# Optimization experiments

Hardware: AMD Instinct MI355X
Metric: run time of the kernel (lower is better)

## Reference

```python
"""Hybrid autoregressive decoder trunk, DEPTH layers, pre-RMSNorm residual blocks.

Even layers: one combined input projection feeds two parallel head groups,
  HGRN2 gated linear recurrence with state expansion (4 heads) and
  RetNet multi-scale retention (4 heads). Both run in chunkwise-recurrent form.
  Their head outputs are concatenated into one output projection.
Odd layers: native sparse attention (NSA) with compressed-block, selected-block
  top-k (gathered) and sliding-window branches, each with its own K/V, mixed by
  sigmoid gates, ALiBi distance penalty on every branch.
Every layer: SwiGLU FFN. Final RMSNorm.

Input x: (BATCH, SEQ, D_MODEL) float32. Output: (BATCH, SEQ, D_MODEL).
"""
import jax, jax.numpy as jnp
from jax import lax
import numpy as np

D_MODEL = 1024
BATCH = 4
SEQ = 8192
DEPTH = 2

HGRN_HEADS = 4
HGRN_DK = D_MODEL // (2 * HGRN_HEADS)
HGRN_DV = D_MODEL // (2 * HGRN_HEADS)
RET_HEADS = 4
RET_DK = D_MODEL // (2 * RET_HEADS)
RET_DV = D_MODEL // (2 * RET_HEADS)
LIN_CHUNK = 64
EVEN_COLS = [HGRN_HEADS * HGRN_DK, HGRN_HEADS * HGRN_DK, HGRN_HEADS * HGRN_DV, HGRN_HEADS * HGRN_DV,
             RET_HEADS * RET_DK, RET_HEADS * RET_DK, RET_HEADS * RET_DV, RET_HEADS * RET_DV]
EVEN_MIX_OUT = HGRN_HEADS * HGRN_DV + RET_HEADS * RET_DV

NSA_HD = 64
NSA_HEADS = D_MODEL // NSA_HD
NSA_KV_GROUPS = 2
CMP_BLOCK = 32
CMP_STRIDE = 16
SLC_BLOCK = 64
SLC_TOPN = 16
WINDOW = 512
Q_BLOCK = 128
KVW = NSA_KV_GROUPS * NSA_HD
ODD_COLS = [NSA_HEADS * NSA_HD, KVW, KVW, KVW, KVW, KVW, KVW, 3 * NSA_HEADS]

FFN_HIDDEN = ((8 * D_MODEL // 3 + 255) // 256) * 256
N_EVEN = (DEPTH + 1) // 2
N_ODD = DEPTH // 2
RMS_EPS = 1e-6
NEG_INF = -1e30
FORCE_SCORE = 1e9


def rmsnorm(x, g):
    xf = x.astype(jnp.float32)
    y = xf * lax.rsqrt(jnp.mean(xf * xf, axis=-1, keepdims=True) + RMS_EPS)
    return (y * g.astype(jnp.float32)).astype(x.dtype)


def split_cols(a, sizes):
    return jnp.split(a, np.cumsum(sizes)[:-1].tolist(), axis=-1)


def to_chunks(a, c):
    b, t, h, d = a.shape
    return a.reshape(b, t // c, c, h, d).transpose(1, 0, 3, 2, 4)


def from_chunks(a):
    n, b, h, c, d = a.shape
    return a.transpose(1, 0, 3, 2, 4).reshape(b, n * c, h, d)


def hgrn2_chunked(q, k, v, log_f):
    """S_t = diag(f_t) S_{t-1} + k_t v_t^T, o_t = S_t^T q_t; q,k,log_f [B,T,H,dk], v [B,T,H,dv]."""
    b_, t_, h_, dk = q.shape
    dv = v.shape[-1]
    c = LIN_CHUNK
    causal = jnp.tril(jnp.ones((c, c), dtype=bool))[:, :, None]

    def step(state, inp):
        qi, ki, vi, gi = inp
        cum = jnp.cumsum(gi, axis=2)
        diff = cum[:, :, :, None, :] - cum[:, :, None, :, :]
        decay = jnp.exp(jnp.where(causal, diff, NEG_INF))
        attn = jnp.einsum('bhid,bhjd,bhijd->bhij', qi, ki, decay)
        out = jnp.einsum('bhij,bhjv->bhiv', attn, vi) + jnp.einsum('bhid,bhdv->bhiv', qi * jnp.exp(cum), state)
        last = cum[:, :, -1:, :]
        state = jnp.exp(last[:, :, 0, :])[..., None] * state + jnp.einsum('bhjd,bhjv->bhdv', ki * jnp.exp(last - cum), vi)
        return state, out

    s0 = jnp.zeros((b_, h_, dk, dv), jnp.float32)
    xs = tuple(to_chunks(a.astype(jnp.float32), c) for a in (q, k, v, log_f))
    _, o = lax.scan(step, s0, xs)
    return from_chunks(o)


def retention_chunked(q, k, v, log_gamma):
    """RetNet chunkwise retention with per-head scalar decay gamma_h; q,k [B,T,H,dk], v [B,T,H,dv]."""
    b_, t_, h_, dk = q.shape
    dv = v.shape[-1]
    c = LIN_CHUNK
    pos = jnp.arange(c, dtype=jnp.float32)
    rel = pos[:, None] - pos[None, :]
    decay = jnp.where(rel[None] >= 0, jnp.exp(jnp.maximum(rel, 0.0)[None] * log_gamma[:, None, None]), 0.0)
    q_decay = jnp.exp((pos + 1.0)[None, :] * log_gamma[:, None])[..., None]
    k_decay = jnp.exp((c - 1.0 - pos)[None, :] * log_gamma[:, None])[..., None]
    chunk_decay = jnp.exp(c * log_gamma)[:, None, None]

    def step(state, inp):
        qi, ki, vi = inp
        attn = jnp.einsum('bhid,bhjd->bhij', qi, ki) * decay
        out = jnp.einsum('bhij,bhjv->bhiv', attn, vi) + jnp.einsum('bhid,bhdv->bhiv', qi * q_decay, state)
        state = chunk_decay * state + jnp.einsum('bhjd,bhjv->bhdv', ki * k_decay, vi)
        return state, out

    s0 = jnp.zeros((b_, h_, dk, dv), jnp.float32)
    xs = tuple(to_chunks(a.astype(jnp.float32), c) for a in (q, k, v))
    _, o = lax.scan(step, s0, xs)
    return from_chunks(o)


def even_mixer(h, w_in, lower_bound, hgrn_norm, ret_norm, w_out):
    b_, t_, _ = h.shape
    hq, hf, hi, hg, rq, rk, rv, rg = split_cols(h @ w_in, EVEN_COLS)
    heads = lambda a, n: a.reshape(b_, t_, n, -1)
    f = lower_bound + (1.0 - lower_bound) * jax.nn.sigmoid(hf.astype(jnp.float32))
    o_h = hgrn2_chunked(heads(jax.nn.silu(hq), HGRN_HEADS), heads(1.0 - f, HGRN_HEADS),
                        heads(hi, HGRN_HEADS), heads(jnp.log(f), HGRN_HEADS))
    o_h = rmsnorm(o_h, hgrn_norm) * jax.nn.silu(heads(hg, HGRN_HEADS).astype(jnp.float32))
    log_gamma = jnp.log(1.0 - jnp.exp2(-5.0 - jnp.arange(RET_HEADS, dtype=jnp.float32)))
    o_r = retention_chunked(heads(rq, RET_HEADS), heads(rk, RET_HEADS) * (RET_DK ** -0.5),
                            heads(rv, RET_HEADS), log_gamma)
    o_r = rmsnorm(o_r, ret_norm) * jax.nn.silu(heads(rg, RET_HEADS).astype(jnp.float32))
    o = jnp.concatenate([o_h.reshape(b_, t_, -1), o_r.reshape(b_, t_, -1)], axis=-1)
    return o.astype(h.dtype) @ w_out


def alibi_slopes(n):
    return jnp.exp2(-8.0 * jnp.arange(1, n + 1, dtype=jnp.float32) / n)


def compress_blocks(k, pos_emb, w1, w2):
    """k [B,T,G,d] -> [B,NC,G,d]; block i covers positions [i*STRIDE, i*STRIDE + CMP_BLOCK)."""
    b_, t_, g_, d = k.shape
    r = CMP_BLOCK // CMP_STRIDE
    ch = k.reshape(b_, t_ // CMP_STRIDE, CMP_STRIDE, g_, d)
    nc = t_ // CMP_STRIDE - r + 1
    blocks = jnp.concatenate([ch[:, j:j + nc] for j in range(r)], axis=2)
    blocks = blocks + pos_emb[None, None, :, None, :]
    flat = blocks.transpose(0, 1, 3, 2, 4).reshape(b_, nc, g_, CMP_BLOCK * d)
    return jax.nn.silu(flat @ w1) @ w2


def cmp_to_slc_overlap(nc, ns):
    c0 = jnp.arange(nc) * CMP_STRIDE
    s0 = jnp.arange(ns) * SLC_BLOCK
    lo = jnp.maximum(c0[:, None], s0[None, :])
    hi = jnp.minimum(c0[:, None] + CMP_BLOCK, s0[None, :] + SLC_BLOCK)
    return (jnp.maximum(hi - lo, 0) / CMP_BLOCK).astype(jnp.float32)


def odd_mixer(h, w_in, cmp_pos_k, cmp_pos_v, cmp_w1_k, cmp_w2_k, cmp_w1_v, cmp_w2_v, w_out):
    b_, t_, _ = h.shape
    H, G, d = NSA_HEADS, NSA_KV_GROUPS, NSA_HD
    R = H // G
    q, kc, vc, ks, vs, kw, vw, gl = split_cols(h @ w_in, ODD_COLS)
    q = q.reshape(b_, t_, H, d) * (d ** -0.5)
    kvh = lambda a: a.reshape(b_, t_, G, d)
    k_cmp = compress_blocks(kvh(kc), cmp_pos_k, cmp_w1_k, cmp_w2_k)
    v_cmp = compress_blocks(kvh(vc), cmp_pos_v, cmp_w1_v, cmp_w2_v)
    nc = k_cmp.shape[1]
    ns = t_ // SLC_BLOCK
    n_sel = min(SLC_TOPN, ns)
    overlap = cmp_to_slc_overlap(nc, ns)
    c_end = jnp.arange(nc) * CMP_STRIDE + CMP_BLOCK - 1
    k_sb = kvh(ks).reshape(b_, ns, SLC_BLOCK, G, d).transpose(0, 3, 1, 2, 4)
    v_sb = kvh(vs).reshape(b_, ns, SLC_BLOCK, G, d).transpose(0, 3, 1, 2, 4)
    kw_pad = jnp.pad(kvh(kw), ((0, 0), (WINDOW, 0), (0, 0), (0, 0)))
    vw_pad = jnp.pad(kvh(vw), ((0, 0), (WINDOW, 0), (0, 0), (0, 0)))
    slopes = alibi_slopes(H).reshape(G, R)
    gates = jax.nn.sigmoid(gl.astype(jnp.float32)).reshape(b_, t_, H, 3)
    gather = jax.vmap(jax.vmap(lambda tbl, ix: tbl[ix]))
    nq = t_ // Q_BLOCK
    f32 = jnp.float32

    def block(args):
        n, qb, gb = args
        qg = qb.reshape(b_, Q_BLOCK, G, R, d)
        t = n * Q_BLOCK + jnp.arange(Q_BLOCK)
        s_c = jnp.einsum('bqgrd,bcgd->bgrqc', qg, k_cmp, preferred_element_type=f32)
        dist_c = (t[:, None] - c_end[None, :]).astype(f32)
        valid_c = dist_c >= 0
        s_c = jnp.where(valid_c, s_c - slopes[None, :, :, None, None] * dist_c, NEG_INF)
        p_c = jax.nn.softmax(s_c, axis=-1) * valid_c
        o_c = jnp.einsum('bgrqc,bcgd->bqgrd', p_c, v_cmp.astype(f32))
        p_slc = jnp.einsum('bgrqc,cj->bgqj', p_c, overlap)
        qblk = t // SLC_BLOCK
        js = jnp.arange(ns)
        forced = (js[None, :] == 0) | (js[None, :] == qblk[:, None]) | (js[None, :] == qblk[:, None] - 1)
        allowed = js[None, :] <= qblk[:, None]
        score = jnp.where(forced, FORCE_SCORE, jnp.where(allowed, p_slc, NEG_INF))
        _, idx = lax.top_k(score, n_sel)
        kg = gather(k_sb, idx)
        vg = gather(v_sb, idx)
        s_s = jnp.einsum('bqgrd,bgqnld->bgrqnl', qg, kg, preferred_element_type=f32)
        spos = idx[..., None] * SLC_BLOCK + jnp.arange(SLC_BLOCK)
        dist_s = (t[None, None, :, None, None] - spos).astype(f32)[:, :, None]
        s_s = jnp.where(dist_s >= 0, s_s - slopes[None, :, :, None, None, None] * dist_s, NEG_INF)
        p_s = jax.nn.softmax(s_s.reshape(b_, G, R, Q_BLOCK, -1), axis=-1).reshape(s_s.shape)
        o_s = jnp.einsum('bgrqnl,bgqnld->bqgrd', p_s, vg.astype(f32))
        kwb = lax.dynamic_slice_in_dim(kw_pad, n * Q_BLOCK, WINDOW + Q_BLOCK, axis=1)
        vwb = lax.dynamic_slice_in_dim(vw_pad, n * Q_BLOCK, WINDOW + Q_BLOCK, axis=1)
        wpos = n * Q_BLOCK - WINDOW + jnp.arange(WINDOW + Q_BLOCK)
        dist_w = t[:, None] - wpos[None, :]
        valid_w = (dist_w >= 0) & (dist_w < WINDOW) & (wpos[None, :] >= 0)
        s_w = jnp.einsum('bqgrd,bkgd->bgrqk', qg, kwb, preferred_element_type=f32)
        s_w = jnp.where(valid_w, s_w - slopes[None, :, :, None, None] * dist_w.astype(f32), NEG_INF)
        p_w = jax.nn.softmax(s_w, axis=-1)
        o_w = jnp.einsum('bgrqk,bkgd->bqgrd', p_w, vwb.astype(f32))
        g5 = gb.reshape(b_, Q_BLOCK, G, R, 3)
        o = g5[..., 0:1] * o_c + g5[..., 1:2] * o_s + g5[..., 2:3] * o_w
        return o.reshape(b_, Q_BLOCK, H * d)

    qblocks = q.reshape(b_, nq, Q_BLOCK, H, d).transpose(1, 0, 2, 3, 4)
    gblocks = gates.reshape(b_, nq, Q_BLOCK, H, 3).transpose(1, 0, 2, 3, 4)
    out = lax.map(block, (jnp.arange(nq), qblocks, gblocks))
    out = out.transpose(1, 0, 2, 3).reshape(b_, t_, H * d)
    return out.astype(h.dtype) @ w_out


def swiglu(h, w_gate_up, w_down):
    g, u = jnp.split(h @ w_gate_up, 2, axis=-1)
    return (jax.nn.silu(g) * u) @ w_down


def setup_inputs(seed: int = 0) -> dict:
    key = jax.random.key(seed)
    ks = jax.random.split(key, 20)
    f32 = jnp.float32
    w = lambda k, shape, fan_in: jax.random.normal(k, shape, f32) * (fan_in ** -0.5)
    gain = lambda k, shape: 1.0 + 0.02 * jax.random.normal(k, shape, f32)
    even_in = sum(EVEN_COLS)
    odd_in = sum(ODD_COLS)
    return {
        'x': jax.random.normal(ks[0], (BATCH, SEQ, D_MODEL), f32),
        'mix_norm': gain(ks[1], (DEPTH, D_MODEL)),
        'ffn_norm': gain(ks[2], (DEPTH, D_MODEL)),
        'final_norm': gain(ks[3], (D_MODEL,)),
        'even_w_in': w(ks[4], (N_EVEN, D_MODEL, even_in), D_MODEL),
        'hgrn_lower_bounds': 0.1 * jax.random.normal(ks[5], (N_EVEN + 1, HGRN_HEADS * HGRN_DK), f32),
        'hgrn_out_norm': gain(ks[6], (N_EVEN, HGRN_DV)),
        'ret_out_norm': gain(ks[7], (N_EVEN, RET_DV)),
        'even_w_out': w(ks[8], (N_EVEN, EVEN_MIX_OUT, D_MODEL), EVEN_MIX_OUT),
        'odd_w_in': w(ks[9], (N_ODD, D_MODEL, odd_in), D_MODEL),
        'cmp_pos_k': 0.1 * jax.random.normal(ks[10], (N_ODD, CMP_BLOCK, NSA_HD), f32),
        'cmp_pos_v': 0.1 * jax.random.normal(ks[11], (N_ODD, CMP_BLOCK, NSA_HD), f32),
        'cmp_w1_k': w(ks[12], (N_ODD, CMP_BLOCK * NSA_HD, NSA_HD), CMP_BLOCK * NSA_HD),
        'cmp_w2_k': w(ks[13], (N_ODD, NSA_HD, NSA_HD), NSA_HD),
        'cmp_w1_v': w(ks[14], (N_ODD, CMP_BLOCK * NSA_HD, NSA_HD), CMP_BLOCK * NSA_HD),
        'cmp_w2_v': w(ks[15], (N_ODD, NSA_HD, NSA_HD), NSA_HD),
        'odd_w_out': w(ks[16], (N_ODD, NSA_HEADS * NSA_HD, D_MODEL), NSA_HEADS * NSA_HD),
        'ffn_w_gate_up': w(ks[17], (DEPTH, D_MODEL, 2 * FFN_HIDDEN), D_MODEL),
        'ffn_w_down': w(ks[18], (DEPTH, FFN_HIDDEN, D_MODEL), FFN_HIDDEN),
    }


def reference(x, mix_norm, ffn_norm, final_norm, even_w_in, hgrn_lower_bounds, hgrn_out_norm,
              ret_out_norm, even_w_out, odd_w_in, cmp_pos_k, cmp_pos_v, cmp_w1_k, cmp_w2_k,
              cmp_w1_v, cmp_w2_v, odd_w_out, ffn_w_gate_up, ffn_w_down):
    lb_all = jnp.cumsum(jax.nn.softmax(hgrn_lower_bounds.astype(jnp.float32), axis=0), axis=0)
    h = x
    for layer in range(DEPTH):
        hn = rmsnorm(h, mix_norm[layer])
        if layer % 2 == 0:
            e = layer // 2
            h = h + even_mixer(hn, even_w_in[e], lb_all[e], hgrn_out_norm[e], ret_out_norm[e], even_w_out[e])
        else:
            o = layer // 2
            h = h + odd_mixer(hn, odd_w_in[o], cmp_pos_k[o], cmp_pos_v[o], cmp_w1_k[o], cmp_w2_k[o],
                              cmp_w1_v[o], cmp_w2_v[o], odd_w_out[o])
        h = h + swiglu(rmsnorm(h, ffn_norm[layer]), ffn_w_gate_up[layer], ffn_w_down[layer])
    return rmsnorm(h, final_norm)
```

## Files before the change

kernel.hip:

```cpp
#include <hip/hip_runtime.h>
#include <hip/hip_cooperative_groups.h>
#include <cstdio>
#include <cstdint>
namespace cg = cooperative_groups;
namespace pg8 {
#define PG8_LAS __attribute__((address_space(3)))
typedef unsigned short bf16_t;
typedef short bf16x8 __attribute__((ext_vector_type(8)));
typedef float f32x4 __attribute__((ext_vector_type(4)));
typedef unsigned u32x4 __attribute__((ext_vector_type(4)));
constexpr int BM = 256, BK = 64, HALF = 128, HTB = HALF * BK * 2  , STAGE_BYTES = 8 * HTB, NXCD = 8, WGM = 8;

__host__ __device__ __forceinline__ int lds_byte(int r, int c) { const int st = (r >> 4) * 2 + (c >> 5), rr = r & 15, cc = c & 31, ob = rr * 64 + cc * 2; return st * 1024 + (ob ^ (((ob >> 9) & 1) << 5)); }
__host__ __device__ __forceinline__ void stage_rc(int b, int& R, int& C) { const int st = b / 1024, sb = b % 1024, swz = sb ^ (((sb >> 9) & 1) << 5); R = (st >> 1) * 16 + swz / 64; C = (st & 1) * 32 + (swz % 64) / 2; }
__host__ __device__ __forceinline__ int perm32(int rho) { const int n = rho >> 4, i = rho & 15; return 8 * (i >> 2) + 4 * n + (i & 3); }

struct Unit { int pm, pn; };
struct Gemm { const bf16_t* A; const bf16_t* Bt; int M, N, K; };

struct StaticOrder {
    int nM, nN, nwg, G, c;
    __host__ __device__ void init(int M, int N, int G_, int c_) { nM = M / BM; nN = N / BM; nwg = nM * nN; G = G_; c = c_; }
    __host__ __device__ bool next(int i, Unit& u) const {
        const long L = (long)i * G + c; if (L >= nwg) return false;
        int wgid = (int)L; { const int q = nwg / NXCD, r = nwg % NXCD, xcd = wgid % NXCD, off = wgid / NXCD; wgid = (xcd < r ? xcd * (q + 1) : r * (q + 1) + (xcd - r) * q) + off; }
        const int nig = WGM * nN, gid = wgid / nig, fm = gid * WGM, gsz = (nM - fm) < WGM ? (nM - fm) : WGM;
        u.pm = fm + ((wgid % nig) % gsz); u.pn = (wgid % nig) / gsz; return true;
    }
    __device__ __forceinline__ void a_ready(const Unit&) const {}
    __device__ __forceinline__ void done(const Unit&) const {}
};

__device__ __forceinline__ unsigned cvt_pk_bf16(float lo, float hi) { unsigned r; asm volatile("v_cvt_pk_bf16_f32 %0, %1, %2" : "=v"(r) : "v"(lo), "v"(hi)); return r; }
template <class Epi, class Sched, bool ALIGN_EPI = false, bool SP2 = false>
__device__ __forceinline__ void gemm_phase(PG8_LAS unsigned char* lds, const Gemm g, const Sched& S, const Epi& E) {
    const int tid = threadIdx.x, wid = __builtin_amdgcn_readfirstlane(tid >> 6), lane = tid & 63, wr = wid >> 2, wc = wid & 3, fr = lane & 15, fq = lane >> 4;
    const int K = g.K, nt = K / BK;
    unsigned voffA[2], voffB[2];
#pragma unroll
    for (int i = 0; i < 2; ++i) { int R, C; stage_rc(tid * 16 + i * 8192, R, C); const int Rb = Epi::PERM ? ((R & ~31) + perm32(R & 31)) : R;
        voffA[i] = (unsigned)(R * K + C) * 2u; voffB[i] = (unsigned)(Rb * K + C) * 2u; }
    const size_t kstep = (size_t)(BK * 2);
    const size_t hstep = (size_t)HALF * K * 2;
    const size_t tstep = 2 * hstep;
    const unsigned ldsw = (unsigned)wid * 1024u;
    const int aoff = lds_byte(wr * 64 + fr, fq * 8), boff = lds_byte(wc * 32 + fr, fq * 8);
#define PG8_SA(b, h) (((b) * 2 + (h)) * HTB)
#define PG8_SB(b, h) ((4 + (b) * 2 + (h)) * HTB)
#define PG8_STAGE(bufoff, gbase, voff) do { _Pragma("unroll") for (int _i = 0; _i < 2; ++_i) \
        __builtin_amdgcn_global_load_lds((const unsigned*)((const char*)(gbase) + (voff)[_i]), (PG8_LAS unsigned*)(lds + (bufoff) + ldsw + _i * 8192), 16, 0, 0); } while (0)
#define PG8_LDA(dst, b, h) do { _Pragma("unroll") for (int m = 0; m < 4; ++m) _Pragma("unroll") for (int k = 0; k < 2; ++k) dst[m][k] = *(const PG8_LAS bf16x8*)(lds + PG8_SA(b, h) + aoff + m * 2048 + k * 1024); } while (0)
#define PG8_LDB(dst, b, h) do { _Pragma("unroll") for (int n = 0; n < 2; ++n) _Pragma("unroll") for (int k = 0; k < 2; ++k) dst[n][k] = *(const PG8_LAS bf16x8*)(lds + PG8_SB(b, h) + boff + n * 2048 + k * 1024); } while (0)
#define PG8_MMA(ai, bj, At, Bt) do { __builtin_amdgcn_s_setprio(1); _Pragma("unroll") for (int m = 0; m < 4; ++m) _Pragma("unroll") for (int n = 0; n < 2; ++n) _Pragma("unroll") for (int k = 0; k < 2; ++k) \
        acc[ai][bj][m][n] = __builtin_amdgcn_mfma_f32_16x16x32_bf16(Bt[n][k], At[m][k], acc[ai][bj][m][n], 0, 0, 0); __builtin_amdgcn_s_setprio(0); } while (0)
#define PG8_WAIT_V(n) asm volatile("s_waitcnt vmcnt(" #n ")" ::: "memory")
#define PG8_WAIT_L(n) asm volatile("s_waitcnt lgkmcnt(" #n ")" ::: "memory")
#define PG8_BAR __builtin_amdgcn_s_barrier()
#define PG8_SCHED __builtin_amdgcn_sched_barrier(0)
    Unit cur, nxt; int ui = 0;
    if (!S.next(0, cur)) return;
    f32x4 acc[2][2][4][2];
#pragma unroll
    for (int a = 0; a < 2; ++a)
#pragma unroll
        for (int b = 0; b < 2; ++b)
#pragma unroll
            for (int m = 0; m < 4; ++m)
#pragma unroll
                for (int n = 0; n < 2; ++n) acc[a][b][m][n] = (f32x4){0.f, 0.f, 0.f, 0.f};
    bf16x8 At[4][2], B0[2][2], B1[2][2];
    const char* cA = (const char*)g.A + (size_t)cur.pm * tstep; const char* cB = (const char*)g.Bt + (size_t)cur.pn * tstep;
    S.a_ready(cur);
    if constexpr (SP2) {
        PG8_STAGE(PG8_SB(0, 0), cB, voffB); PG8_STAGE(PG8_SB(0, 1), cB + hstep, voffB); PG8_STAGE(PG8_SA(0, 0), cA, voffA); PG8_STAGE(PG8_SA(0, 1), cA + hstep, voffA);
        if (wr == 1) PG8_BAR;
        PG8_WAIT_V(2); PG8_BAR;
        PG8_STAGE(PG8_SB(1, 0), cB + kstep, voffB); PG8_STAGE(PG8_SA(1, 0), cA + kstep, voffA); PG8_STAGE(PG8_SB(1, 1), cB + hstep + kstep, voffB);
        PG8_WAIT_V(6); PG8_BAR;
    } else {
        PG8_STAGE(PG8_SB(0, 0), cB, voffB); PG8_STAGE(PG8_SA(0, 0), cA, voffA); PG8_STAGE(PG8_SB(0, 1), cB + hstep, voffB); PG8_STAGE(PG8_SA(0, 1), cA + hstep, voffA);
        if (wr == 1) PG8_BAR;
        PG8_WAIT_V(4); PG8_BAR;
        PG8_STAGE(PG8_SB(1, 0), cB + kstep, voffB); PG8_STAGE(PG8_SA(1, 0), cA + kstep, voffA); PG8_STAGE(PG8_SB(1, 1), cB + hstep + kstep, voffB);
        PG8_WAIT_V(6); PG8_BAR;
    }
    for (;;) {
        const bool has_next = S.next(ui + 1, nxt);
        const char* nA = has_next ? (const char*)g.A + (size_t)nxt.pm * tstep : cA; const char* nB = has_next ? (const char*)g.Bt + (size_t)nxt.pn * tstep : cB;
        for (int t = 0; t < nt; t += 2) {
            const bool last = (t == nt - 2);
            const char* a1 = cA + (size_t)(t + 1) * kstep;
            const char* a2 = last ? nA : cA + (size_t)(t + 2) * kstep; const char* b2 = last ? nB : cB + (size_t)(t + 2) * kstep;
            const char* a3 = a2 + kstep; const char* b3 = b2 + kstep;
            if (last && has_next) S.a_ready(nxt);
            if constexpr (SP2) {
            PG8_LDB(B0, 0, 0); PG8_LDB(B1, 0, 1); PG8_SCHED; PG8_LDA(At, 0, 0); PG8_STAGE(PG8_SA(1, 1), a1 + hstep, voffA);
            PG8_WAIT_V(8); PG8_WAIT_L(0); PG8_BAR; PG8_MMA(0, 0, At, B0); PG8_MMA(0, 1, At, B1); PG8_BAR; PG8_SCHED;
            PG8_LDA(At, 0, 1); PG8_STAGE(PG8_SB(0, 0), b2, voffB); PG8_STAGE(PG8_SB(0, 1), b2 + hstep, voffB); PG8_STAGE(PG8_SA(0, 0), a2, voffA);
            PG8_WAIT_V(8); PG8_WAIT_L(0); PG8_BAR; PG8_MMA(1, 0, At, B0); PG8_MMA(1, 1, At, B1); PG8_BAR; PG8_SCHED;
            PG8_LDB(B0, 1, 0); PG8_LDB(B1, 1, 1); PG8_SCHED; PG8_LDA(At, 1, 0); PG8_STAGE(PG8_SA(0, 1), a2 + hstep, voffA);
            PG8_WAIT_V(8); PG8_WAIT_L(0); PG8_BAR; PG8_MMA(0, 0, At, B0); PG8_MMA(0, 1, At, B1); PG8_BAR; PG8_SCHED;
            PG8_LDA(At, 1, 1); PG8_STAGE(PG8_SB(1, 0), b3, voffB); PG8_STAGE(PG8_SB(1, 1), b3 + hstep, voffB); PG8_STAGE(PG8_SA(1, 0), a3, voffA);
            PG8_WAIT_V(8); PG8_WAIT_L(0); PG8_BAR; PG8_MMA(1, 0, At, B0); PG8_MMA(1, 1, At, B1); PG8_BAR; PG8_SCHED;
            } else {
            PG8_LDB(B0, 0, 0); PG8_SCHED; PG8_LDA(At, 0, 0); PG8_STAGE(PG8_SA(1, 1), a1 + hstep, voffA);
            PG8_WAIT_L(8); PG8_BAR; PG8_WAIT_L(0); PG8_MMA(0, 0, At, B0); PG8_BAR; PG8_SCHED;
            PG8_LDB(B1, 0, 1); PG8_STAGE(PG8_SB(0, 0), b2, voffB);
            PG8_BAR; PG8_WAIT_L(0); PG8_MMA(0, 1, At, B1); PG8_BAR;
            PG8_LDA(At, 0, 1); PG8_STAGE(PG8_SA(0, 0), a2, voffA);
            PG8_BAR; PG8_WAIT_L(0); PG8_MMA(1, 0, At, B0); PG8_BAR; PG8_SCHED;
            PG8_STAGE(PG8_SB(0, 1), b2 + hstep, voffB);
            PG8_WAIT_V(6); PG8_BAR; PG8_MMA(1, 1, At, B1); PG8_BAR;
            PG8_LDB(B0, 1, 0); PG8_SCHED; PG8_LDA(At, 1, 0); PG8_STAGE(PG8_SA(0, 1), a2 + hstep, voffA);
            PG8_WAIT_L(8); PG8_BAR; PG8_WAIT_L(0); PG8_MMA(0, 0, At, B0); PG8_BAR; PG8_SCHED;
            PG8_LDB(B1, 1, 1); PG8_STAGE(PG8_SB(1, 0), b3, voffB);
            PG8_BAR; PG8_WAIT_L(0); PG8_MMA(0, 1, At, B1); PG8_BAR;
            PG8_LDA(At, 1, 1); PG8_STAGE(PG8_SA(1, 0), a3, voffA);
            PG8_BAR; PG8_WAIT_L(0); PG8_MMA(1, 0, At, B0); PG8_BAR; PG8_SCHED;
            PG8_STAGE(PG8_SB(1, 1), b3 + hstep, voffB);
            PG8_WAIT_V(6); PG8_BAR; PG8_MMA(1, 1, At, B1); PG8_BAR;
            }
        }
        if constexpr (ALIGN_EPI) { if (wr == 0) PG8_BAR; }
        if constexpr (!Epi::AFTER_DRAIN) { E(acc, cur, wr, wc, fr, fq); S.done(cur); }
        if (!has_next) break;
#pragma unroll
        for (int a = 0; a < 2; ++a)
#pragma unroll
            for (int b = 0; b < 2; ++b)
#pragma unroll
                for (int m = 0; m < 4; ++m)
#pragma unroll
                    for (int n = 0; n < 2; ++n) acc[a][b][m][n] = (f32x4){0.f, 0.f, 0.f, 0.f};
        cur = nxt; cA = nA; cB = nB; ++ui;
        if constexpr (ALIGN_EPI) { if (wr == 1) PG8_BAR; }
    }
    PG8_WAIT_V(0);
    if constexpr (!ALIGN_EPI) { if (wr == 0) PG8_BAR; }
    PG8_BAR;
    if constexpr (Epi::AFTER_DRAIN) { E.fused(acc, cur, wr, wc, fr, fq, lds, wid, lane); S.done(cur); }
#undef PG8_SA
#undef PG8_SB
#undef PG8_STAGE
#undef PG8_LDA
#undef PG8_LDB
#undef PG8_MMA
#undef PG8_WAIT_V
#undef PG8_WAIT_L
#undef PG8_BAR
#undef PG8_SCHED
}
}
#define GAS __attribute__((address_space(1)))
#define LAS __attribute__((address_space(3)))
#define DI __device__ __forceinline__
typedef unsigned short bf16;
typedef short bf16x8 __attribute__((ext_vector_type(8)));
typedef short s16x4 __attribute__((ext_vector_type(4)));
typedef float f32x4 __attribute__((ext_vector_type(4)));
typedef float f32x2 __attribute__((ext_vector_type(2)));
typedef unsigned u32x4 __attribute__((ext_vector_type(4)));
typedef unsigned u32x2 __attribute__((ext_vector_type(2)));
typedef __bf16 bf16x2_t __attribute__((ext_vector_type(2)));
#define MFMA16(a, b, c) __builtin_amdgcn_mfma_f32_16x16x32_bf16((a), (b), (c), 0, 0, 0)

constexpr int NB = 4, T = 8192, D = 1024, M = NB * T, FF = 2816;
constexpr int EIN = 4096, OIN = 1840, OINP = 2048;
constexpr float RMS_EPS = 1e-6f, LOG2E = 1.4426950408889634f;
constexpr size_t MiB = 1u << 20;
constexpr size_t WS_EIN = 0, WS_EOUT = 8 * MiB, WS_OIN = 10 * MiB, WS_OOUT = 14 * MiB, WS_GU = 16 * MiB, WS_DN = 38 * MiB;
constexpr size_t WS_W1K = 49 * MiB, WS_W1V = WS_W1K + 256 * 1024, WS_W2K = WS_W1V + 256 * 1024, WS_W2V = WS_W2K + 8192;
constexpr size_t WS_CTL = 56 * MiB, CTL_BYTES = 16384, WS_RS = 57 * MiB;
constexpr size_t WS_DEC = 52 * MiB, WS_KCMP = 54 * MiB, WS_VCMPT = WS_KCMP + 512 * 1024;
constexpr size_t WS_Y = 64 * MiB;
constexpr size_t WS_VST = 192 * MiB, WS_VWT = 200 * MiB, WS_HB = 240 * MiB;
constexpr size_t WS_HN = 320 * MiB, WS_ST = 384 * MiB, WS_END = 512 * MiB;
constexpr size_t GU_STRIDE = (size_t)2 * FF * D, DN_STRIDE = (size_t)D * FF;
constexpr int LDS_BYTES = 147456;

DI unsigned pk2(float lo, float hi) { f32x2 v = {lo, hi}; return __builtin_bit_cast(unsigned, __builtin_convertvector(v, bf16x2_t)); }
DI bf16 f2bf(float f) { return (bf16)(pk2(f, 0.f) & 0xffffu); }
DI float bf2f(bf16 x) { return __uint_as_float(((unsigned)x) << 16); }
DI float bflo(unsigned w) { return __uint_as_float(w << 16); }
DI float bfhi(unsigned w) { return __uint_as_float(w & 0xffff0000u); }
DI float wave_sum(float v) {
#pragma unroll
    for (int o = 1; o < 64; o <<= 1) v += __shfl_xor(v, o);
    return v;
}
DI float ex2(float x) { return __builtin_amdgcn_exp2f(x); }
DI float sigmoidf_(float x) { return __builtin_amdgcn_rcpf(1.0f + __expf(-x)); }
DI float siluf_(float x) { return x * __builtin_amdgcn_rcpf(1.0f + __expf(-x)); }

DI float rowscale(const float* rs, int row, int fq) {
    const f32x4 p = *(const f32x4*)(rs + (size_t)row * 16 + 4 * fq);
    float s = (p.x + p.y) + (p.z + p.w); s += __shfl_xor(s, 16); s += __shfl_xor(s, 32);
    return rsqrtf(s * (1.f / D) + RMS_EPS);
}
struct EpiStore {
    static constexpr bool PERM = true, AFTER_DRAIN = false;
    bf16* O; int ldc; const float* rs;
    DI void operator()(const pg8::f32x4 (&acc)[2][2][4][2], const pg8::Unit& u, int wr, int wc, int fr, int fq) const {
        const int row0 = u.pm * 256 + wr * 64 + fr, col0 = u.pn * 256 + wc * 32 + 8 * fq;
#pragma unroll
        for (int ai = 0; ai < 2; ++ai)
#pragma unroll
            for (int m = 0; m < 4; ++m) { const int row = row0 + ai * 128 + m * 16; bf16* rowp = O + (size_t)row * ldc + col0;
                const float r = rs ? rowscale(rs, row, fq) : 1.f;
#pragma unroll
                for (int bj = 0; bj < 2; ++bj) { const pg8::f32x4 v0 = acc[ai][bj][m][0] * r, v1 = acc[ai][bj][m][1] * r;
                    u32x4 w; w.x = pk2(v0[0], v0[1]); w.y = pk2(v0[2], v0[3]); w.z = pk2(v1[0], v1[1]); w.w = pk2(v1[2], v1[3]);
                    *(u32x4*)(rowp + bj * 128) = w; } }
    }
};
struct EpiStoreLA {
    static constexpr bool PERM = true, AFTER_DRAIN = false;
    bf16* O;
    DI void operator()(const pg8::f32x4 (&acc)[2][2][4][2], const pg8::Unit& u, int wr, int wc, int fr, int fq) const {
        const int row0 = u.pm * 256 + wr * 64 + fr, col0 = u.pn * 256 + wc * 32 + 8 * fq;
#pragma unroll
        for (int ai = 0; ai < 2; ++ai)
#pragma unroll
            for (int m = 0; m < 4; ++m) { const int row = row0 + ai * 128 + m * 16; const int bb = row >> 13, n = (row >> 6) & 127, r = row & 63;
#pragma unroll
                for (int bj = 0; bj < 2; ++bj) { const int col = col0 + bj * 128; const int arr = (col >> 9) & 3, hh = ((col >> 11) << 2) | ((col >> 7) & 3), c = col & 127;
                    const pg8::f32x4 v0 = acc[ai][bj][m][0], v1 = acc[ai][bj][m][1];
                    u32x4 w; w.x = pk2(v0[0], v0[1]); w.y = pk2(v0[2], v0[3]); w.z = pk2(v1[0], v1[1]); w.w = pk2(v1[2], v1[3]);
                    *(u32x4*)(O + ((size_t)((((bb * 8 + hh) * 128 + n) * 4 + arr)) << 13) + r * 128 + c) = w; } }
    }
};
struct EpiSwiglu {
    static constexpr bool PERM = true, AFTER_DRAIN = false;
    bf16* O; const float* rs;
    DI void operator()(const pg8::f32x4 (&acc)[2][2][4][2], const pg8::Unit& u, int wr, int wc, int fr, int fq) const {
        const int row0 = u.pm * 256 + wr * 64 + fr, col0 = u.pn * 128 + wc * 32 + 8 * fq;
#pragma unroll
        for (int ai = 0; ai < 2; ++ai)
#pragma unroll
            for (int m = 0; m < 4; ++m) { const int row = row0 + ai * 128 + m * 16; bf16* rowp = O + (size_t)row * FF + col0;
                const float rsc = rowscale(rs, row, fq);
                float r[8];
#pragma unroll
                for (int n = 0; n < 2; ++n)
#pragma unroll
                    for (int e = 0; e < 4; ++e) { const float g = acc[ai][0][m][n][e] * rsc, up = acc[ai][1][m][n][e] * rsc; r[n * 4 + e] = g * __builtin_amdgcn_rcpf(1.0f + __expf(-g)) * up; }
                u32x4 w; w.x = pk2(r[0], r[1]); w.y = pk2(r[2], r[3]); w.z = pk2(r[4], r[5]); w.w = pk2(r[6], r[7]);
                *(u32x4*)rowp = w; }
    }
};
struct EpiResid {
    static constexpr bool PERM = false, AFTER_DRAIN = false;
    const float* base; float* out; bf16* hb; float* rs;
    DI void operator()(const pg8::f32x4 (&acc)[2][2][4][2], const pg8::Unit& u, int wr, int wc, int fr, int fq) const {
        const int row0 = u.pm * 256 + wr * 64 + fr, col0 = u.pn * 256 + wc * 32 + 4 * fq;
#pragma unroll
        for (int ai = 0; ai < 2; ++ai)
#pragma unroll
            for (int m = 0; m < 4; ++m) { const int row = row0 + ai * 128 + m * 16; const size_t off = (size_t)row * D + col0; float ss = 0.f;
#pragma unroll
                for (int bj = 0; bj < 2; ++bj)
#pragma unroll
                    for (int n = 0; n < 2; ++n) { const f32x4 bs = *(const f32x4*)(base + off + bj * 128 + n * 16); const pg8::f32x4 a = acc[ai][bj][m][n];
                        f32x4 o; o.x = bs.x + a[0]; o.y = bs.y + a[1]; o.z = bs.z + a[2]; o.w = bs.w + a[3]; *(f32x4*)(out + off + bj * 128 + n * 16) = o;
                        if (hb) { u32x2 hw; hw.x = pk2(o.x, o.y); hw.y = pk2(o.z, o.w); *(u32x2*)(hb + off + bj * 128 + n * 16) = hw; ss += (o.x * o.x + o.y * o.y) + (o.z * o.z + o.w * o.w); } }
                if (hb) { ss += __shfl_xor(ss, 16); ss += __shfl_xor(ss, 32); if (fq == 0) rs[(size_t)row * 16 + u.pn * 4 + wc] = ss; } }
    }
};

DI void transpose_item(const float* W, int K, int N, int Npad, bf16* WT, int mode, LAS float* scr, int item, int lane, const float* gk = nullptr) {
    const int nblk = Npad / 32, kb = item / nblk, nb = item % nblk, k0 = 64 * kb, n0 = 32 * nb;
    const int nl = n0 + (lane & 31);
#pragma unroll 8
    for (int i = 0; i < 32; ++i) { const int kk = 2 * i + (lane >> 5); const float gv = gk ? gk[k0 + kk] : 1.f; scr[kk * 33 + (lane & 31)] = (nl < N) ? W[(size_t)(k0 + kk) * N + nl] * gv : 0.f; }
    asm volatile("s_waitcnt lgkmcnt(0)" ::: "memory");
    const int c = lane & 7;
    int drow0 = n0;
    if (mode == 1) { drow0 = (n0 < FF) ? (256 * (n0 >> 7) + (n0 & 127)) : (256 * ((n0 - FF) >> 7) + 128 + ((n0 - FF) & 127)); }
#pragma unroll
    for (int j = 0; j < 4; ++j) { const int n = (lane >> 3) + 8 * j; const LAS float* s = scr + (8 * c) * 33 + n;
        u32x4 o; o.x = pk2(s[0 * 33], s[1 * 33]); o.y = pk2(s[2 * 33], s[3 * 33]); o.z = pk2(s[4 * 33], s[5 * 33]); o.w = pk2(s[6 * 33], s[7 * 33]);
        *(u32x4*)(WT + (size_t)(drow0 + n) * K + k0 + 8 * c) = o; }
    asm volatile("s_waitcnt lgkmcnt(0)" ::: "memory");
}
DI void norm_rows_bf16(const float* h, const float* g, bf16* out, int gw, int ngw, int lane) {
    f32x4 gv[4];
#pragma unroll
    for (int j = 0; j < 4; ++j) gv[j] = *((const f32x4*)g + lane + 64 * j);
    for (int m = gw; m < M; m += ngw) {
        const f32x4* xr = (const f32x4*)(h + (size_t)m * D) + lane; f32x4 v[4]; float s = 0.f;
#pragma unroll
        for (int j = 0; j < 4; ++j) { v[j] = xr[64 * j]; s += (v[j].x * v[j].x + v[j].y * v[j].y) + (v[j].z * v[j].z + v[j].w * v[j].w); }
        const float r = rsqrtf(wave_sum(s) * (1.f / D) + RMS_EPS);
        u32x2* o8 = (u32x2*)(out + (size_t)m * D) + lane;
#pragma unroll
        for (int j = 0; j < 4; ++j) { u32x2 w; w.x = pk2(v[j].x * r * gv[j].x, v[j].y * r * gv[j].y); w.y = pk2(v[j].z * r * gv[j].z, v[j].w * r * gv[j].w); o8[64 * j] = w; }
    }
}
DI void norm_rows_f32_inplace(float* h, const float* g, int gw, int ngw, int lane) {
    f32x4 gv[4];
#pragma unroll
    for (int j = 0; j < 4; ++j) gv[j] = *((const f32x4*)g + lane + 64 * j);
    for (int m = gw; m < M; m += ngw) {
        f32x4* xr = (f32x4*)(h + (size_t)m * D) + lane; f32x4 v[4]; float s = 0.f;
#pragma unroll
        for (int j = 0; j < 4; ++j) { v[j] = xr[64 * j]; s += (v[j].x * v[j].x + v[j].y * v[j].y) + (v[j].z * v[j].z + v[j].w * v[j].w); }
        const float r = rsqrtf(wave_sum(s) * (1.f / D) + RMS_EPS);
#pragma unroll
        for (int j = 0; j < 4; ++j) { f32x4 o; o.x = v[j].x * r * gv[j].x; o.y = v[j].y * r * gv[j].y; o.z = v[j].z * r * gv[j].z; o.w = v[j].w * r * gv[j].w; xr[64 * j] = o; }
    }
}
typedef GAS unsigned gu32;
#define XB_TMO      128
#define XB_XCNT(j)  (256  + 64 * (j))
#define XB_XSUB(j)  (1280 + 64 * (j))
#define XB_XGEN(j)  (2304 + 64 * (j))
#define XB_TOP      3328
#define XB_TOPGEN   3392
#define XCD_BAR_WORDS 3456
#define XB_SPIN_CAP (1u << 18)

__device__ __forceinline__ unsigned xb_ld(unsigned* p)              { return __hip_atomic_load(p, __ATOMIC_RELAXED, __HIP_MEMORY_SCOPE_AGENT); }
__device__ __forceinline__ unsigned xb_add(unsigned* p, unsigned v) { return __hip_atomic_fetch_add(p, v, __ATOMIC_RELAXED, __HIP_MEMORY_SCOPE_AGENT); }
__device__ __forceinline__ unsigned xb_xcc_id() { return (unsigned)__builtin_amdgcn_s_getreg((3 << 11) | 20) & 0xFu; }
#define XB_SPIN(cond, bar) do { unsigned _sp = 0; while (cond) { __builtin_amdgcn_s_sleep(1); \
    if ((++_sp & 255u) == 0u) { if (xb_ld(&(bar)[XB_TMO])) break; if (_sp > XB_SPIN_CAP) { atomicAdd(&(bar)[XB_TMO], 1u); break; } } } } while (0)

struct XcdBarrier {
    unsigned* bar; unsigned x;
    volatile LAS unsigned* st;
};

__device__ __forceinline__ XcdBarrier xcd_barrier_post(unsigned* bar, volatile LAS unsigned* st) {
    XcdBarrier b; b.bar = bar; b.x = xb_xcc_id(); b.st = st;
    if (threadIdx.x == 0) (void)xb_add(&bar[XB_XCNT(b.x)], 1u);
    return b;
}
__device__ __forceinline__ void xcd_barrier_complete(unsigned* bar, unsigned x, unsigned& nloc, unsigned& nx) {
    const unsigned G = gridDim.x * gridDim.y * gridDim.z;
    unsigned sum, cnt, mine, sp = 0u;
    for (;;) {
        sum = 0u; cnt = 0u; mine = 0u;
#pragma unroll
        for (unsigned j = 0; j < 16; ++j) { const unsigned c = xb_ld(&bar[XB_XCNT(j)]); sum += c; cnt += (c > 0u) ? 1u : 0u; mine = (j == x) ? c : mine; }
        if (sum == G) break;
        __builtin_amdgcn_s_sleep(1);
        if ((++sp & 255u) == 0u) { if (xb_ld(&bar[XB_TMO])) break; if (sp > XB_SPIN_CAP) { atomicAdd(&bar[XB_TMO], 1u); break; } }
    }
    nloc = mine > 0u ? mine : 1u; nx = cnt > 0u ? cnt : 1u;
}

__device__ __forceinline__ void xcd_barrier(const XcdBarrier& b) {
    asm volatile("s_waitcnt vmcnt(0)" ::: "memory");
    __syncthreads();
    if (threadIdx.x == 0) {
        unsigned* bar = b.bar;
        __builtin_amdgcn_s_waitcnt(0);
        unsigned nloc = b.st[0], nx = b.st[1];
        if (nloc == 0u) { xcd_barrier_complete(bar, b.x, nloc, nx); b.st[0] = nloc; b.st[1] = nx; }
        const unsigned old = xb_add(&bar[XB_XSUB(b.x)], 1u);
        const unsigned gen = old / nloc;
        if (old + 1u == (gen + 1u) * nloc) {
            __builtin_amdgcn_fence(__ATOMIC_RELEASE, "agent");
            asm volatile("s_waitcnt vmcnt(0)" ::: "memory");
            const unsigned og = xb_add(&bar[XB_TOP], 1u);
            const unsigned tg = og / nx;
            if (og + 1u == (tg + 1u) * nx) xb_add(&bar[XB_TOPGEN], 1u);
            else XB_SPIN(xb_ld(&bar[XB_TOPGEN]) == tg, bar);
            __builtin_amdgcn_fence(__ATOMIC_ACQUIRE, "agent");
            xb_add(&bar[XB_XGEN(b.x)], 1u);
            asm volatile("s_waitcnt vmcnt(0)" ::: "memory");
        } else {
            XB_SPIN(xb_ld(&bar[XB_XGEN(b.x)]) == gen, bar);
            __builtin_amdgcn_fence(__ATOMIC_ACQUIRE, "agent");
            asm volatile("s_waitcnt vmcnt(0)" ::: "memory");
        }
    }
    __syncthreads();
}
constexpr int LA_UNITS = NB * 8 * 128;
constexpr int KT_LD = 72, QT_LD = 136;
#define LA_BAR() do { asm volatile("s_waitcnt lgkmcnt(0)" ::: "memory"); __builtin_amdgcn_s_barrier(); asm volatile("" ::: "memory"); } while (0)
struct LaRaw { unsigned f[16], qv[16], v[16]; float lba, lbb; };
template <bool WANT_Q>
DI void la_issue(const bf16* Y0, const float* lbraw, int unit, int d, int rg, LaRaw& R) {
    const int hh = (unit >> 7) & 7;
    const bf16* Yb = Y0 + ((size_t)unit << 15) + (16 * rg) * 128 + d;
#pragma unroll
    for (int e = 0; e < 16; ++e) { R.f[e] = Yb[8192 + e * 128]; if (WANT_Q) R.qv[e] = Yb[e * 128]; R.v[e] = Yb[16384 + e * 128]; }
    const int li = (hh & 3) * 128 + d; R.lba = lbraw[li]; R.lbb = lbraw[512 + li];
    asm volatile("" ::: "memory");
}
template <bool WANT_Q>
DI void la_math(const LaRaw& R, int hh, float (&fd)[16], float (&kk)[16], float (&qq)[16]) {
    if (hh < 4) {
        const float mx = fmaxf(R.lba, R.lbb), ea = __expf(R.lba - mx), eb = __expf(R.lbb - mx), lbv = ea / (ea + eb);
#pragma unroll
        for (int e = 0; e < 16; ++e) { const float x = bf2f((bf16)R.f[e]); const float f = lbv + (1.f - lbv) * sigmoidf_(x); fd[e] = f; kk[e] = 1.f - f;
            if (WANT_Q) qq[e] = siluf_(bf2f((bf16)R.qv[e])); }
    } else {
        const int r = hh - 4; const float gam = 1.f - exp2f(-5.f - (float)r);
#pragma unroll
        for (int e = 0; e < 16; ++e) { fd[e] = gam; kk[e] = bf2f((bf16)R.f[e]) * 0.08838834764831845f; if (WANT_Q) qq[e] = bf2f((bf16)R.qv[e]); }
    }
}
DI void la_store_vt(const LaRaw& R, int d, int rg, LAS bf16* VT) {
    LAS u32x4* dst = (LAS u32x4*)(VT + d * KT_LD + 16 * rg);
    dst[0] = (u32x4){R.v[0] | (R.v[1] << 16), R.v[2] | (R.v[3] << 16), R.v[4] | (R.v[5] << 16), R.v[6] | (R.v[7] << 16)};
    dst[1] = (u32x4){R.v[8] | (R.v[9] << 16), R.v[10] | (R.v[11] << 16), R.v[12] | (R.v[13] << 16), R.v[14] | (R.v[15] << 16)};
}
DI void la_state_phase(const bf16* Y0, const float* lbraw, bf16* ST, float* DEC, LAS unsigned char* lds) {
    LAS bf16* KT = (LAS bf16*)lds; LAS bf16* VT = KT + 128 * KT_LD; LAS float* tot = (LAS float*)(VT + 128 * KT_LD);
    const int tid = threadIdx.x, lane = tid & 63, w = tid >> 6, l15 = lane & 15, q = lane >> 4, d = tid & 127, rg = tid >> 7;
    LaRaw R;
    if ((int)blockIdx.x < LA_UNITS) la_issue<false>(Y0, lbraw, blockIdx.x, d, rg, R);
    for (int unit = blockIdx.x; unit < LA_UNITS; unit += gridDim.x) {
        const int hh = (unit >> 7) & 7;
        float fd[16], kk[16], qq[16];
        LaRaw R2; { const int nx = unit + (int)gridDim.x; la_issue<false>(Y0, lbraw, nx < LA_UNITS ? nx : unit, d, rg, R2); }
        la_math<false>(R, hh, fd, kk, qq);
        float run = 1.f;
#pragma unroll
        for (int e = 15; e >= 0; --e) { kk[e] *= run; run *= fd[e]; }
        tot[rg * 128 + d] = run;
        la_store_vt(R, d, rg, VT);
        LA_BAR();
        float post = 1.f, last = 1.f;
#pragma unroll
        for (int g2 = 0; g2 < 4; ++g2) { const float tv = tot[g2 * 128 + d]; if (g2 > rg) post *= tv; last *= tv; }
        unsigned wv[8];
#pragma unroll
        for (int e = 0; e < 8; ++e) wv[e] = pk2(kk[2 * e] * post, kk[2 * e + 1] * post);
        LAS u32x4* dst = (LAS u32x4*)(KT + d * KT_LD + 16 * rg);
        dst[0] = (u32x4){wv[0], wv[1], wv[2], wv[3]}; dst[1] = (u32x4){wv[4], wv[5], wv[6], wv[7]};
        if (rg == 0) DEC[(size_t)unit * 128 + d] = last;
        LA_BAR();
        f32x4 acc[8];
#pragma unroll
        for (int dt = 0; dt < 8; ++dt) acc[dt] = (f32x4){0.f, 0.f, 0.f, 0.f};
#pragma unroll
        for (int ks = 0; ks < 2; ++ks) { const bf16x8 bv = *(const LAS bf16x8*)(VT + (16 * w + l15) * KT_LD + 32 * ks + 8 * q);
#pragma unroll
            for (int dt = 0; dt < 8; ++dt) { const bf16x8 ak = *(const LAS bf16x8*)(KT + (16 * dt + l15) * KT_LD + 32 * ks + 8 * q); acc[dt] = MFMA16(ak, bv, acc[dt]); } }
        bf16* so = ST + (size_t)unit * 16384 + (16 * w + l15) * 128 + 4 * q;
#pragma unroll
        for (int dt = 0; dt < 8; ++dt) { u32x2 o; o.x = pk2(acc[dt][0], acc[dt][1]); o.y = pk2(acc[dt][2], acc[dt][3]); *(u32x2*)(so + 16 * dt) = o; }
        R = R2;
        LA_BAR();
    }
}
DI void la_scan_phase(bf16* ST, const float* DEC) {
    const int gid = blockIdx.x * 512 + threadIdx.x, nth = gridDim.x * 512;
    for (int wk = gid; wk < 32 * 4096; wk += nth) {
        const int bh = wk >> 12, e4 = (wk & 4095) * 4, d = e4 & 127;
        f32x4 s = {0.f, 0.f, 0.f, 0.f};
        bf16* sp = ST + (size_t)bh * 128 * 16384 + e4; const float* dp = DEC + (size_t)bh * 128 * 128 + d;
        for (int n0 = 0; n0 < 128; n0 += 8) {
            u32x2 uv[8]; f32x4 dv[8];
#pragma unroll
            for (int i = 0; i < 8; ++i) { uv[i] = *(const u32x2*)(sp + (size_t)(n0 + i) * 16384); dv[i] = *(const f32x4*)(dp + (size_t)(n0 + i) * 128); }
#pragma unroll
            for (int i = 0; i < 8; ++i) { u32x2 o; o.x = pk2(s.x, s.y); o.y = pk2(s.z, s.w); *(u32x2*)(sp + (size_t)(n0 + i) * 16384) = o;
                s.x = dv[i].x * s.x + bflo(uv[i].x); s.y = dv[i].y * s.y + bfhi(uv[i].x); s.z = dv[i].z * s.z + bflo(uv[i].y); s.w = dv[i].w * s.w + bfhi(uv[i].y); }
        }
    }
}
DI void la_out_phase(const bf16* Y0, const float* lbraw, const bf16* ST, const float* gh, const float* gr, bf16* MIX, LAS unsigned char* lds) {
    LAS bf16* QT = (LAS bf16*)lds; LAS bf16* K2 = QT + 64 * QT_LD; LAS bf16* QS = K2 + 64 * QT_LD; LAS bf16* VT = QS + 64 * QT_LD;
    LAS float* tot = (LAS float*)(VT + 128 * KT_LD); LAS float* ssq = tot + 512; LAS float* gnl = ssq + 128;
    LAS bf16* SB = (LAS bf16*)(gnl + 256);
    LAS bf16* GB = SB + 128 * QT_LD;
    const int tid = threadIdx.x, lane = tid & 63, w = tid >> 6, l15 = lane & 15, q = lane >> 4, d = tid & 127, rg = tid >> 7;
    const int it = w & 3, vh = w >> 2;
    if (tid < 256) gnl[tid] = tid < 128 ? gh[tid] : gr[tid - 128];
    __syncthreads();
    const int irow = 16 * it + l15;
    LaRaw R;
    if ((int)blockIdx.x < LA_UNITS) la_issue<true>(Y0, lbraw, blockIdx.x, d, rg, R);
    u32x4 s2[4], g2r[2];
#define LA_FETCH_SG(un) { const bf16* sp_ = ST + ((size_t)(un) << 14); const bf16* gq_ = Y0 + ((size_t)(un) << 15) + 24576; \
        _Pragma("unroll") for (int c_ = 0; c_ < 4; ++c_) s2[c_] = *(const u32x4*)(sp_ + (size_t)(tid + 512 * c_) * 8); \
        _Pragma("unroll") for (int c_ = 0; c_ < 2; ++c_) g2r[c_] = *(const u32x4*)(gq_ + (size_t)(tid + 512 * c_) * 8); asm volatile("" ::: "memory"); }
#define LA_STORE_SG() { \
        _Pragma("unroll") for (int c_ = 0; c_ < 4; ++c_) { const int ch_ = tid + 512 * c_; *(LAS u32x4*)(SB + (ch_ >> 4) * QT_LD + (ch_ & 15) * 8) = s2[c_]; } \
        _Pragma("unroll") for (int c_ = 0; c_ < 2; ++c_) { const int ch_ = tid + 512 * c_; *(LAS u32x4*)(GB + (ch_ >> 4) * QT_LD + (ch_ & 15) * 8) = g2r[c_]; } }
    LA_FETCH_SG(blockIdx.x)
    LA_STORE_SG()
    for (int unit = blockIdx.x; unit < LA_UNITS; unit += gridDim.x) {
        const int b = unit >> 10, hh = (unit >> 7) & 7, n = unit & 127;
        const int row0 = b * T + n * 64;
        float fd[16], kk[16], qq[16];
        LaRaw R2; { const int nx = unit + (int)gridDim.x, un = nx < LA_UNITS ? nx : unit; la_issue<true>(Y0, lbraw, un, d, rg, R2); LA_FETCH_SG(un) }
#ifndef A3_REP
#define A3_REP 1
#endif
#pragma unroll 1
        for (int rep5_ = 0; rep5_ < A3_REP; ++rep5_) {
        la_math<true>(R, hh, fd, kk, qq);
        float run = 1.f;
#pragma unroll
        for (int e = 0; e < 16; ++e) { run *= fd[e]; fd[e] = run; }
        tot[rg * 128 + d] = run;
        la_store_vt(R, d, rg, VT);
        LA_BAR();
        float pre = 1.f;
#pragma unroll
        for (int g2 = 0; g2 < 4; ++g2) { const float tv = tot[g2 * 128 + d]; if (g2 < rg) pre *= tv; }
        const float ref = tot[d] * tot[128 + d], iref = __builtin_amdgcn_rcpf(ref);
#pragma unroll
        for (int e = 0; e < 16; ++e) { const float P = pre * fd[e], qP = qq[e] * P; const int j = 16 * rg + e;
            QT[j * QT_LD + d] = f2bf(qP * iref); K2[j * QT_LD + d] = f2bf(kk[e] * ref * __builtin_amdgcn_rcpf(P)); QS[j * QT_LD + d] = f2bf(qP); }
        LA_BAR();
        }
#ifndef A3B_REP
#define A3B_REP 1
#endif
#pragma unroll 1
        for (int rep6_ = 0; rep6_ < A3B_REP; ++rep6_) {
        f32x4 at[4];
#pragma unroll
        for (int jt = 0; jt < 4; ++jt) at[jt] = (f32x4){0.f, 0.f, 0.f, 0.f};
#pragma unroll
        for (int ks = 0; ks < 4; ++ks) { const bf16x8 bq = *(const LAS bf16x8*)(QT + (16 * it + l15) * QT_LD + 32 * ks + 8 * q);
#pragma unroll
            for (int jt = 0; jt < 4; ++jt) { const bf16x8 ak = *(const LAS bf16x8*)(K2 + (16 * jt + l15) * QT_LD + 32 * ks + 8 * q); at[jt] = MFMA16(ak, bq, at[jt]); } }
#pragma unroll
        for (int jt = 0; jt < 4; ++jt)
#pragma unroll
            for (int r = 0; r < 4; ++r) { const int j = 16 * jt + 4 * q + r; if (j > irow) at[jt][r] = 0.f; }
        f32x4 o[4];
#pragma unroll
        for (int vt = 0; vt < 4; ++vt) o[vt] = (f32x4){0.f, 0.f, 0.f, 0.f};
#pragma unroll
        for (int k2 = 0; k2 < 2; ++k2) {
            u32x4 pw; pw.x = pk2(at[2 * k2][0], at[2 * k2][1]); pw.y = pk2(at[2 * k2][2], at[2 * k2][3]); pw.z = pk2(at[2 * k2 + 1][0], at[2 * k2 + 1][1]); pw.w = pk2(at[2 * k2 + 1][2], at[2 * k2 + 1][3]);
            const bf16x8 pf = __builtin_bit_cast(bf16x8, pw);
#pragma unroll
            for (int vt = 0; vt < 4; ++vt) { const LAS bf16* vp = VT + (64 * vh + 16 * vt + l15) * KT_LD + 32 * k2 + 4 * q;
                const u32x2 lo = *(const LAS u32x2*)vp, hi = *(const LAS u32x2*)(vp + 16);
                const bf16x8 av = __builtin_bit_cast(bf16x8, ((u32x4){lo.x, lo.y, hi.x, hi.y})); o[vt] = MFMA16(av, pf, o[vt]); }
        }
#pragma unroll
        for (int ks = 0; ks < 4; ++ks) { const bf16x8 bq = *(const LAS bf16x8*)(QS + (16 * it + l15) * QT_LD + 32 * ks + 8 * q);
#pragma unroll
            for (int vt = 0; vt < 4; ++vt) { const bf16x8 as = *(const LAS bf16x8*)(SB + (64 * vh + 16 * vt + l15) * QT_LD + 32 * ks + 8 * q); o[vt] = MFMA16(as, bq, o[vt]); } }
        float ss = 0.f;
#pragma unroll
        for (int vt = 0; vt < 4; ++vt) ss += (o[vt][0] * o[vt][0] + o[vt][1] * o[vt][1]) + (o[vt][2] * o[vt][2] + o[vt][3] * o[vt][3]);
        ss += __shfl_xor(ss, 16); ss += __shfl_xor(ss, 32);
        if (q == 0) ssq[vh * 64 + irow] = ss;
        LA_BAR();
        const float rs = rsqrtf((ssq[irow] + ssq[64 + irow]) * (1.f / 128.f) + RMS_EPS);
        const LAS float* gn = gnl + (hh < 4 ? 0 : 128);
        bf16* op = MIX + (size_t)(row0 + irow) * D + hh * 128;
#pragma unroll
        for (int vt = 0; vt < 4; ++vt) { const int v0 = 64 * vh + 16 * vt + 4 * q; const f32x4 gv = *(const LAS f32x4*)(gn + v0); const u32x2 gw = *(const LAS u32x2*)(GB + irow * QT_LD + v0);
            u32x2 ow; ow.x = pk2(o[vt][0] * rs * gv.x * siluf_(bflo(gw.x)), o[vt][1] * rs * gv.y * siluf_(bfhi(gw.x)));
            ow.y = pk2(o[vt][2] * rs * gv.z * siluf_(bflo(gw.y)), o[vt][3] * rs * gv.w * siluf_(bfhi(gw.y))); *(u32x2*)(op + v0) = ow; }
        if (A3B_REP > 1) LA_BAR();
        }
        LA_BAR();
        LA_STORE_SG()
        R = R2;
        LA_BAR();
    }
#undef LA_FETCH_SG
#undef LA_STORE_SG
}
constexpr int NC = 511, NCP = 512;
DI void nsa_compress_phase(const bf16* Y1, const float* posk, const float* posv, const bf16* w1kT, const bf16* w1vT, const bf16* w2kT, const bf16* w2vT,
                           bf16* KCMP, bf16* VCMPT, LAS unsigned char* lds, int gw, int ngw, int lane) {
    const int l15 = lane & 15, q = lane >> 4, wv = (threadIdx.x >> 6), grp = wv >> 2, nt = wv & 3;
    LAS bf16* h1s = (LAS bf16*)lds + grp * 16 * 72;
    for (int base = 0; base < 512; base += ngw / 4) {
        int task = base + (gw >> 2); const bool tvalid = task < 512; if (!tvalid) task = 511;
        const int kv = task & 1, rt = task >> 1;
        int r = rt * 16 + l15; const bool rvalid = tvalid && (r < NB * NC * 2); if (r >= NB * NC * 2) r = NB * NC * 2 - 1;
        const int b = r / (NC * 2), rem = r % (NC * 2), i = rem >> 1, g = rem & 1;
        const bf16* src = Y1 + (size_t)(b * T + 16 * i) * OINP + (kv ? 1152 : 1024) + g * 64;
        const float* pos = kv ? posv : posk; const bf16* w1 = (kv ? w1vT : w1kT) + (size_t)(16 * nt + l15) * 2048; const bf16* w2 = kv ? w2vT : w2kT;
        f32x4 acc = {0.f, 0.f, 0.f, 0.f};
#pragma unroll 8
        for (int ks = 0; ks < 64; ++ks) {
            const int p = ks >> 1, d0 = (ks & 1) * 32 + 8 * q;
            const u32x4 xv = *(const u32x4*)(src + (size_t)p * OINP + d0);
            const f32x4 p0 = *(const f32x4*)(pos + p * 64 + d0), p1 = *(const f32x4*)(pos + p * 64 + d0 + 4);
            u32x4 bw; bw.x = pk2(bflo(xv.x) + p0.x, bfhi(xv.x) + p0.y); bw.y = pk2(bflo(xv.y) + p0.z, bfhi(xv.y) + p0.w);
            bw.z = pk2(bflo(xv.z) + p1.x, bfhi(xv.z) + p1.y); bw.w = pk2(bflo(xv.w) + p1.z, bfhi(xv.w) + p1.w);
            const bf16x8 af = *(const bf16x8*)(w1 + 32 * ks + 8 * q);
            acc = MFMA16(af, __builtin_bit_cast(bf16x8, bw), acc);
        }
        { u32x2 hw; hw.x = pk2(siluf_(acc[0]), siluf_(acc[1])); hw.y = pk2(siluf_(acc[2]), siluf_(acc[3])); *(LAS u32x2*)(h1s + l15 * 72 + 16 * nt + 4 * q) = hw; }
        __syncthreads();
        f32x4 o2 = {0.f, 0.f, 0.f, 0.f};
#pragma unroll
        for (int k2 = 0; k2 < 2; ++k2) { const bf16x8 bf = *(const LAS bf16x8*)(h1s + l15 * 72 + 32 * k2 + 8 * q);
            const bf16x8 av = *(const bf16x8*)(w2 + (16 * nt + l15) * 64 + 32 * k2 + 8 * q); o2 = MFMA16(av, bf, o2); }
        if (rvalid) {
            if (kv == 0) { u32x2 ow; ow.x = pk2(o2[0], o2[1]); ow.y = pk2(o2[2], o2[3]); *(u32x2*)(KCMP + ((size_t)(b * 2 + g) * NCP + i) * 64 + 16 * nt + 4 * q) = ow; }
            else { bf16* op = VCMPT + (size_t)(b * 2 + g) * 64 * NCP + i;
#pragma unroll
                for (int r2 = 0; r2 < 4; ++r2) op[(size_t)(16 * nt + 4 * q + r2) * NCP] = f2bf(o2[r2]); }
        }
        __syncthreads();
    }
    for (int z = gw * 64 + lane; z < NB * 2 * 64; z += ngw * 64) { const int bg = z >> 6, dd = z & 63; KCMP[((size_t)bg * NCP + NC) * 64 + dd] = 0; VCMPT[((size_t)bg * 64 + dd) * NCP + NC] = 0; }
}
DI void nsa_vt_phase(const bf16* Y1, bf16* VST, bf16* VWT, int gw, int ngw, int lane) {
    for (int task = gw; task < 2 * NB * 2 * 128; task += ngw) {
        const int which = task & 1, g = (task >> 1) & 1, b = (task >> 2) & 3, blk = task >> 4;
        const int t = blk * 64 + lane;
        const bf16* src = Y1 + (size_t)(b * T + t) * OINP + (which ? 1664 : 1408) + g * 64;
        bf16* dst = (which ? VWT : VST) + (size_t)(b * 2 + g) * 64 * T + t;
        u32x4 v[8];
#pragma unroll
        for (int c = 0; c < 8; ++c) v[c] = *(const u32x4*)(src + 8 * c);
#pragma unroll
        for (int c = 0; c < 8; ++c) {
            dst[(size_t)(8 * c + 0) * T] = (bf16)(v[c].x & 0xffff); dst[(size_t)(8 * c + 1) * T] = (bf16)(v[c].x >> 16);
            dst[(size_t)(8 * c + 2) * T] = (bf16)(v[c].y & 0xffff); dst[(size_t)(8 * c + 3) * T] = (bf16)(v[c].y >> 16);
            dst[(size_t)(8 * c + 4) * T] = (bf16)(v[c].z & 0xffff); dst[(size_t)(8 * c + 5) * T] = (bf16)(v[c].z >> 16);
            dst[(size_t)(8 * c + 6) * T] = (bf16)(v[c].w & 0xffff); dst[(size_t)(8 * c + 7) * T] = (bf16)(v[c].w >> 16);
        }
    }
}
#define LDS_BAR() do { asm volatile("s_waitcnt lgkmcnt(0)" ::: "memory"); __builtin_amdgcn_s_barrier(); asm volatile("" ::: "memory"); } while (0)
constexpr int TL = 80;
constexpr int SLAB_LD = 132;
constexpr float C1 = 0.125f * LOG2E;
DI void tile_fetch(const bf16* kg, int ldk, const bf16* vg, int ldv, int tid, u32x4& kr, u32x4& vr) {
    const int r = tid >> 3, c = (tid & 7) * 8;
    kr = *(const u32x4*)(kg + (size_t)r * ldk + c); vr = *(const u32x4*)(vg + (size_t)r * ldv + c);
    asm volatile("" ::: "memory");
}
DI void tile_store(LAS bf16* Kb, LAS bf16* Vb, int tid, u32x4 kr, u32x4 vr) {
    const int r = tid >> 3, c = (tid & 7) * 8;
    *(LAS u32x4*)(Kb + r * TL + c) = kr;
    const int g32 = c & 32, k0 = c & 31, k1 = k0 + 4;
    const int p0 = 8 * ((k0 & 15) >> 2) + 4 * (k0 >> 4), p1 = 8 * ((k1 & 15) >> 2) + 4 * (k1 >> 4);
    *(LAS u32x2*)(Vb + r * TL + g32 + p0) = (u32x2){vr.x, vr.y}; *(LAS u32x2*)(Vb + r * TL + g32 + p1) = (u32x2){vr.z, vr.w};
}
DI void tile_scores(const LAS bf16* Kb, const bf16x8 (&qf)[2], int l15, int q, f32x4 (&sc)[4]) {
#pragma unroll
    for (int x = 0; x < 4; ++x) { sc[x] = (f32x4){0.f, 0.f, 0.f, 0.f};
#pragma unroll
        for (int ks = 0; ks < 2; ++ks) { const bf16x8 a = *(const LAS bf16x8*)(Kb + (16 * x + l15) * TL + 32 * ks + 8 * q); sc[x] = MFMA16(a, qf[ks], sc[x]); } }
}
DI void tile_pv(const LAS bf16* Vb, const float (&p)[16], f32x4 (&acc)[4], int l15, int q) {
#pragma unroll
    for (int k2 = 0; k2 < 2; ++k2) {
        u32x4 pw; pw.x = pk2(p[8 * k2], p[8 * k2 + 1]); pw.y = pk2(p[8 * k2 + 2], p[8 * k2 + 3]); pw.z = pk2(p[8 * k2 + 4], p[8 * k2 + 5]); pw.w = pk2(p[8 * k2 + 6], p[8 * k2 + 7]);
        const bf16x8 pf = __builtin_bit_cast(bf16x8, pw);
#pragma unroll
        for (int dt = 0; dt < 4; ++dt) { const bf16x8 av = *(const LAS bf16x8*)(Vb + (16 * dt + l15) * TL + 32 * k2 + 8 * q); acc[dt] = MFMA16(av, pf, acc[dt]); }
    }
}
template <bool MASKED, int KS>
DI float tile_probs(const f32x4 (&sc)[4], float (&p)[16], int d0, float slope2, unsigned lim, bool extra) {
    const float A = -slope2 * (float)d0; f32x2 ps = {0.f, 0.f};
    const f32x2 r01 = {0.f, slope2 * (float)KS}, r23 = {slope2 * (float)(2 * KS), slope2 * (float)(3 * KS)};
#pragma unroll
    for (int x = 0; x < 4; ++x) { const float bx = slope2 * (float)(16 * KS * x) + A;
        const f32x2 s01 = {sc[x][0], sc[x][1]}, s23 = {sc[x][2], sc[x][3]};
        f32x2 v01 = s01 * C1 + (r01 + bx), v23 = s23 * C1 + (r23 + bx);
        if (MASKED) { const int kb = 16 * KS * x;
            v01.x = (extra && ((unsigned)(d0 - kb) < lim)) ? v01.x : -INFINITY; v01.y = (extra && ((unsigned)(d0 - kb - KS) < lim)) ? v01.y : -INFINITY;
            v23.x = (extra && ((unsigned)(d0 - kb - 2 * KS) < lim)) ? v23.x : -INFINITY; v23.y = (extra && ((unsigned)(d0 - kb - 3 * KS) < lim)) ? v23.y : -INFINITY; }
        f32x2 p01, p23; p01.x = ex2(v01.x); p01.y = ex2(v01.y); p23.x = ex2(v23.x); p23.y = ex2(v23.y); ps += p01; ps += p23;
        p[4 * x] = p01.x; p[4 * x + 1] = p01.y; p[4 * x + 2] = p23.x; p[4 * x + 3] = p23.y; }
    return ps.x + ps.y;
}
template <bool MASKED>
DI void tile_step(const LAS bf16* Kb, const LAS bf16* Vb, const bf16x8 (&qf)[2], f32x4 (&acc)[4], float& lp, int d0, float slope2, unsigned lim, bool extra, int l15, int q) {
    f32x4 sc[4]; tile_scores(Kb, qf, l15, q, sc);
    float p[16]; lp += tile_probs<MASKED, 1>(sc, p, d0, slope2, lim, extra);
    tile_pv(Vb, p, acc, l15, q);
}
DI void nsa_attn_phase(const bf16* Y1, const bf16* KCMP, const bf16* VCMPT, const bf16* VST, const bf16* VWT, bf16* MIX, LAS unsigned char* lds) {
    LAS bf16* KB0 = (LAS bf16*)lds;
    LAS bf16* VB0 = KB0 + 2 * 64 * TL;
    LAS float* slab = (LAS float*)(lds + 4 * 64 * TL * 2);
    LAS float* pslc = slab + 8 * 16 * SLAB_LD;
    LAS unsigned* selm = (LAS unsigned*)(pslc + 16 * 128);
    LAS unsigned* uni = selm + 64;
    LAS unsigned* blist = uni + 4;
    LAS float* invl = (LAS float*)(blist + 132);
    const int tid = threadIdx.x, lane = tid & 63, w = tid >> 6, l15 = lane & 15, q = lane >> 4;
    LAS float* myslab = slab + w * 16 * SLAB_LD;
#define KBUF(i) (KB0 + ((i) & 1) * 64 * TL)
#define VBUF(i) (VB0 + ((i) & 1) * 64 * TL)
    for (int u = blockIdx.x; u < NB * 2 * (T / 16); u += gridDim.x) {
        const int b = u & 3, g = (u >> 2) & 1;
        int tile = u >> 3;
        if ((int)gridDim.x == 256) { const int wq = (int)blockIdx.x >> 3, k = u >> 8; tile = k < 8 ? 8 * wq + k : 512 - 8 * (wq + 1) + (k - 8); }
        const int t0 = tile * 16, qblk = t0 >> 6;
        const int h = g * 8 + w; const float slope = exp2f(-0.5f * (float)(h + 1)), slope2 = slope * LOG2E;
        const int t = t0 + l15; const size_t row = (size_t)b * T + t;
        bf16x8 qf[2];
        qf[0] = *(const bf16x8*)(Y1 + row * OINP + h * 64 + 8 * q); qf[1] = *(const bf16x8*)(Y1 + row * OINP + h * 64 + 32 + 8 * q);
        const bf16* gl = Y1 + row * OINP + 1792 + h * 3;
        const float g0 = sigmoidf_(bf2f(gl[0])), g1 = sigmoidf_(bf2f(gl[1])), g2 = sigmoidf_(bf2f(gl[2]));
        f32x4 ot[4];
        u32x4 kr, vr, kr2, vr2;
        {
            const bf16* kc = KCMP + (size_t)(b * 2 + g) * NCP * 64; const bf16* vct = VCMPT + (size_t)(b * 2 + g) * 64 * NCP;
            const int nst = tile >= 1 ? ((tile - 1) >> 6) + 1 : 0;
            const int dc = t - 31 - 64 * q;
            float lp = 0.f, carry = 0.f;
            f32x4 acc[4];
#pragma unroll
            for (int dt = 0; dt < 4; ++dt) acc[dt] = (f32x4){0.f, 0.f, 0.f, 0.f};
            float inv = 0.f;
            {
#define CMP_FETCH(idx, KR, VR) { const int i_ = (idx) < nst ? (idx) : nst - 1; tile_fetch(kc + (size_t)(64 * i_) * 64, 64, vct + 64 * i_, NCP, tid, KR, VR); }
#define CMP_COMPUTE(s, KB, VB) { \
                    f32x4 sc[4]; tile_scores(KB, qf, l15, q, sc); \
                    float sv[16]; \
                    const int d0 = dc - 1024 * (s); \
                    if (64 * (s) + 63 <= tile - 2) lp += tile_probs<false, 16>(sc, sv, d0, slope2, 0x7fffffffu, true); \
                    else lp += tile_probs<true, 16>(sc, sv, d0, slope2, 0x7fffffffu, true); \
                    _Pragma("unroll") for (int x = 0; x < 4; ++x) { const float hf_ = 0.5f * sv[4 * x + 3]; \
                        const float up_ = __shfl(hf_, (lane + 48) & 63);     \
                        myslab[l15 * SLAB_LD + 16 * (s) + 4 * x + q] = ((sv[4 * x] + sv[4 * x + 1]) + (sv[4 * x + 2] + hf_)) + (q > 0 ? up_ : carry); \
                        carry = up_; } \
                    tile_pv(VB, sv, acc, l15, q); }
                if (nst > 0) {
                    CMP_FETCH(0, kr, vr) tile_store(KBUF(0), VBUF(0), tid, kr, vr); CMP_FETCH(1, kr, vr)
                    LDS_BAR();
                    int s = 0;
                    for (; s + 1 < nst; s += 2) {
                        CMP_FETCH(s + 2, kr2, vr2) CMP_COMPUTE(s, KBUF(0), VBUF(0)) tile_store(KBUF(1), VBUF(1), tid, kr, vr); LDS_BAR();
                        CMP_FETCH(s + 3, kr, vr) CMP_COMPUTE(s + 1, KBUF(1), VBUF(1)) tile_store(KBUF(0), VBUF(0), tid, kr2, vr2); LDS_BAR();
                    }
                    if (s < nst) { CMP_COMPUTE(s, KBUF(0), VBUF(0)) LDS_BAR(); }
                }
#undef CMP_FETCH
#undef CMP_COMPUTE
                float l = lp; l += __shfl_xor(l, 16); l += __shfl_xor(l, 32); inv = l > 0.f ? 1.0f / l : 0.f;
                if (q == 0) { invl[w * 16 + l15] = inv; myslab[l15 * SLAB_LD + 16 * nst] = carry; }
            }
            const float gi = g0 * inv;
#pragma unroll
            for (int dt = 0; dt < 4; ++dt) { ot[dt][0] = gi * acc[dt][0]; ot[dt][1] = gi * acc[dt][1]; ot[dt][2] = gi * acc[dt][2]; ot[dt][3] = gi * acc[dt][3]; }
        }
        LDS_BAR();
#ifndef SELN_REP
#define SELN_REP 1
#endif
        unsigned u0 = 0, u1 = 0, u2 = 0, u3 = 0, am0 = 0, am1 = 0, am2 = 0, am3 = 0;
#pragma unroll 1
        for (int rep3_ = 0; rep3_ < SELN_REP; ++rep3_) {
        {
            const int tokA = 2 * w, tokB = 2 * w + 1;
            float sA0 = 0.f, sA1 = 0.f, sB0 = 0.f, sB1 = 0.f;
#pragma unroll
            for (int ww = 0; ww < 8; ++ww) { const float ilA = invl[ww * 16 + tokA], ilB = invl[ww * 16 + tokB];
                sA0 += slab[(ww * 16 + tokA) * SLAB_LD + lane] * ilA; sA1 += slab[(ww * 16 + tokA) * SLAB_LD + lane + 64] * ilA;
                sB0 += slab[(ww * 16 + tokB) * SLAB_LD + lane] * ilB; sB1 += slab[(ww * 16 + tokB) * SLAB_LD + lane + 64] * ilB; }
            const int j0 = lane, j1 = lane + 64;
            const bool v0 = j0 <= qblk, v1 = j1 <= qblk;
            const bool f0 = (j0 == 0) || (j0 == qblk) || (j0 == qblk - 1), f1 = (j1 == qblk) || (j1 == qblk - 1);
            const unsigned kA0 = f0 ? 0x7f000000u : __float_as_uint(sA0), kA1 = f1 ? 0x7f000000u : __float_as_uint(sA1);
            const unsigned kB0 = f0 ? 0x7f000000u : __float_as_uint(sB0), kB1 = f1 ? 0x7f000000u : __float_as_uint(sB1);
            unsigned TA = 0u, TB = 0u;
#pragma unroll 1
            for (int bit = 30; bit >= 0; --bit) { const unsigned trA = TA | (1u << bit), trB = TB | (1u << bit);
                const int cA = __popcll(__ballot(v0 && kA0 >= trA)) + __popcll(__ballot(v1 && kA1 >= trA));
                const int cB = __popcll(__ballot(v0 && kB0 >= trB)) + __popcll(__ballot(v1 && kB1 >= trB));
                if (cA >= 16) TA = trA; if (cB >= 16) TB = trB; }
            const unsigned long long lt = (1ull << lane) - 1ull;
#define SEL_FINISH(tok, k0, k1, Tk) { \
                const bool gt0 = v0 && k0 > Tk, gt1 = v1 && k1 > Tk, eq0 = v0 && k0 == Tk, eq1 = v1 && k1 == Tk; \
                const unsigned long long mq0 = __ballot(eq0), mq1 = __ballot(eq1); \
                const int need = 16 - (__popcll(__ballot(gt0)) + __popcll(__ballot(gt1))); \
                const int r0 = __popcll(mq0 & lt), r1 = __popcll(mq0) + __popcll(mq1 & lt);        \
                const unsigned long long m0 = __ballot(gt0 || (eq0 && r0 < need)), m1 = __ballot(gt1 || (eq1 && r1 < need)); \
                if (lane == 0) { selm[(tok) * 4 + 0] = (unsigned)m0; selm[(tok) * 4 + 1] = (unsigned)(m0 >> 32); selm[(tok) * 4 + 2] = (unsigned)m1; selm[(tok) * 4 + 3] = (unsigned)(m1 >> 32); } }
            SEL_FINISH(tokA, kA0, kA1, TA)
            SEL_FINISH(tokB, kB0, kB1, TB)
#undef SEL_FINISH
        }
        LDS_BAR();
        unsigned om = selm[lane], am = om;
        om |= __shfl_xor(om, 4); om |= __shfl_xor(om, 8); om |= __shfl_xor(om, 16); om |= __shfl_xor(om, 32);
        am &= __shfl_xor(am, 4); am &= __shfl_xor(am, 8); am &= __shfl_xor(am, 16); am &= __shfl_xor(am, 32);
        u0 = __builtin_amdgcn_readlane(om, 0); u1 = __builtin_amdgcn_readlane(om, 1); u2 = __builtin_amdgcn_readlane(om, 2); u3 = __builtin_amdgcn_readlane(om, 3);
        am0 = __builtin_amdgcn_readlane(am, 0); am1 = __builtin_amdgcn_readlane(am, 1); am2 = __builtin_amdgcn_readlane(am, 2); am3 = __builtin_amdgcn_readlane(am, 3);
        if (tid < 128) { const int wd = tid >> 5, bt = tid & 31;
            const unsigned uw = wd == 0 ? u0 : wd == 1 ? u1 : wd == 2 ? u2 : u3;
            if ((uw >> bt) & 1u) { const int pos = (wd > 0 ? __popc(u0) : 0) + (wd > 1 ? __popc(u1) : 0) + (wd > 2 ? __popc(u2) : 0) + __popc(uw & ((1u << bt) - 1u)); blist[pos] = (unsigned)tid; } }
        if (SELN_REP > 1) LDS_BAR();
        }
        const int nsel = __popc(u0) + __popc(u1) + __popc(u2) + __popc(u3);
        LDS_BAR();
#ifndef SEL_REP
#define SEL_REP 1
#endif
#pragma unroll 1
        for (int rep2_ = 0; rep2_ < SEL_REP; ++rep2_) {
            const bf16* kb = Y1 + (size_t)b * T * OINP + 1280 + g * 64; const bf16* vt = VST + (size_t)(b * 2 + g) * 64 * T;
            float lp = 0.f; f32x4 acc[4];
#pragma unroll
            for (int dt = 0; dt < 4; ++dt) acc[dt] = (f32x4){0.f, 0.f, 0.f, 0.f};
#define SEL_FETCH(idx, KR, VR) { const int i_ = (idx) < nsel ? (idx) : nsel - 1; const int j_ = (int)__builtin_amdgcn_readfirstlane((int)blist[i_]); tile_fetch(kb + (size_t)(64 * j_) * OINP, OINP, vt + 64 * j_, T, tid, KR, VR); }
#define SEL_COMPUTE(i, KB, VB) { \
                const int j = (int)__builtin_amdgcn_readfirstlane((int)blist[i]); \
                const int wd = j >> 5; const unsigned aw = wd == 0 ? am0 : wd == 1 ? am1 : wd == 2 ? am2 : am3; \
                const int d0 = t - 64 * j - 4 * q; \
                if (((aw >> (j & 31)) & 1u) && j < qblk) tile_step<false>(KB, VB, qf, acc, lp, d0, slope2, 0x7fffffffu, true, l15, q); \
                else { const bool selb = (selm[l15 * 4 + wd] >> (j & 31)) & 1u; tile_step<true>(KB, VB, qf, acc, lp, d0, slope2, 0x7fffffffu, selb, l15, q); } }
            {
                SEL_FETCH(0, kr, vr) tile_store(KBUF(0), VBUF(0), tid, kr, vr); SEL_FETCH(1, kr, vr)
                LDS_BAR();
                int i = 0;
                for (; i + 1 < nsel; i += 2) {
                    SEL_FETCH(i + 2, kr2, vr2) SEL_COMPUTE(i, KBUF(0), VBUF(0)) tile_store(KBUF(1), VBUF(1), tid, kr, vr); LDS_BAR();
                    SEL_FETCH(i + 3, kr, vr) SEL_COMPUTE(i + 1, KBUF(1), VBUF(1)) tile_store(KBUF(0), VBUF(0), tid, kr2, vr2); LDS_BAR();
                }
                if (i < nsel) { SEL_COMPUTE(i, KBUF(0), VBUF(0)) LDS_BAR(); }
            }
#undef SEL_FETCH
#undef SEL_COMPUTE
            float l = lp; l += __shfl_xor(l, 16); l += __shfl_xor(l, 32);
            const float sc = l > 0.f ? g1 * (1.0f / SEL_REP) / l : 0.f;
#pragma unroll
            for (int dt = 0; dt < 4; ++dt) { ot[dt][0] += sc * acc[dt][0]; ot[dt][1] += sc * acc[dt][1]; ot[dt][2] += sc * acc[dt][2]; ot[dt][3] += sc * acc[dt][3]; }
        }
#ifndef WIN_REP
#define WIN_REP 1
#endif
#pragma unroll 1
        for (int rep_ = 0; rep_ < WIN_REP; ++rep_) {
            const bf16* kb = Y1 + (size_t)b * T * OINP + 1536 + g * 64; const bf16* vt = VWT + (size_t)(b * 2 + g) * 64 * T;
            float lp = 0.f; f32x4 acc[4];
#pragma unroll
            for (int dt = 0; dt < 4; ++dt) acc[dt] = (f32x4){0.f, 0.f, 0.f, 0.f};
            int kstart = t0 - 511; kstart = kstart < 0 ? 0 : (kstart & ~63);
            const int nw = ((t0 + 15 - kstart) >> 6) + 1;
#define WIN_FETCH(idx, KR, VR) { const int i_ = (idx) < nw ? (idx) : nw - 1; const int k_ = kstart + 64 * i_; tile_fetch(kb + (size_t)k_ * OINP, OINP, vt + k_, T, tid, KR, VR); }
#define WIN_COMPUTE(i, KB, VB) { \
                const int key0 = kstart + 64 * (i); \
                const int d0 = t - key0 - 4 * q; \
                if (key0 + 63 <= t0 && key0 >= t0 - 496) tile_step<false>(KB, VB, qf, acc, lp, d0, slope2, 512u, true, l15, q); \
                else tile_step<true>(KB, VB, qf, acc, lp, d0, slope2, 512u, true, l15, q); }
            {
                WIN_FETCH(0, kr, vr) tile_store(KBUF(0), VBUF(0), tid, kr, vr); WIN_FETCH(1, kr, vr)
                LDS_BAR();
                int i = 0;
                for (; i + 1 < nw; i += 2) {
                    WIN_FETCH(i + 2, kr2, vr2) WIN_COMPUTE(i, KBUF(0), VBUF(0)) tile_store(KBUF(1), VBUF(1), tid, kr, vr); LDS_BAR();
                    WIN_FETCH(i + 3, kr, vr) WIN_COMPUTE(i + 1, KBUF(1), VBUF(1)) tile_store(KBUF(0), VBUF(0), tid, kr2, vr2); LDS_BAR();
                }
                if (i < nw) { WIN_COMPUTE(i, KBUF(0), VBUF(0)) LDS_BAR(); }
            }
#undef WIN_FETCH
#undef WIN_COMPUTE
            float l = lp; l += __shfl_xor(l, 16); l += __shfl_xor(l, 32);
            const float sc = l > 0.f ? g2 * (1.0f / WIN_REP) / l : 0.f;
#pragma unroll
            for (int dt = 0; dt < 4; ++dt) { ot[dt][0] += sc * acc[dt][0]; ot[dt][1] += sc * acc[dt][1]; ot[dt][2] += sc * acc[dt][2]; ot[dt][3] += sc * acc[dt][3]; }
        }
        bf16* op = MIX + row * D + h * 64 + 4 * q;
#pragma unroll
        for (int dt = 0; dt < 4; ++dt) { u32x2 ow; ow.x = pk2(ot[dt][0], ot[dt][1]); ow.y = pk2(ot[dt][2], ot[dt][3]); *(u32x2*)(op + 16 * dt) = ow; }
    }
#undef KBUF
#undef VBUF
}
struct Args { const float* in[19]; float* out; unsigned char* ws; int ph_lo, ph_hi; };
constexpr int N_PHASES = 18;
template <class Epi>
DI void run_gemm(LAS unsigned char* lds, const bf16* A, const bf16* Bt, int N, int K, const Epi& E) {
    pg8::Gemm g{A, Bt, M, N, K}; pg8::StaticOrder S; S.init(M, N, (int)gridDim.x, (int)blockIdx.x);
    pg8::gemm_phase<Epi, pg8::StaticOrder, true, true>(lds, g, S, E);
}
__global__ void __launch_bounds__(512, 2) mega(Args a) {
    extern __shared__ __attribute__((aligned(16))) unsigned char lds_raw[];
    LAS unsigned char* lds = (LAS unsigned char*)lds_raw;
    cg::grid_group grid = cg::this_grid();
    volatile LAS unsigned* bst = (volatile LAS unsigned*)(lds + 147456 - 64);
    if (threadIdx.x < 2) bst[threadIdx.x] = 0u;
    __syncthreads();
    XcdBarrier xbar = xcd_barrier_post((unsigned*)(a.ws + WS_CTL), bst);
    const int tid = threadIdx.x, lane = tid & 63, wave = __builtin_amdgcn_readfirstlane(tid >> 6);
    const int gw = blockIdx.x * 8 + wave, ngw = gridDim.x * 8;
#define WSP(off) ((bf16*)(a.ws + (off)))
#define W_EIN WSP(WS_EIN)
#define W_EOUT WSP(WS_EOUT)
#define W_OIN WSP(WS_OIN)
#define W_OOUT WSP(WS_OOUT)
#define W_GU WSP(WS_GU)
#define W_DN WSP(WS_DN)
#define W1K WSP(WS_W1K)
#define W1V WSP(WS_W1V)
#define W2K WSP(WS_W2K)
#define W2V WSP(WS_W2V)
#define DEC ((float*)(a.ws + WS_DEC))
#define KCMP WSP(WS_KCMP)
#define VCMPT WSP(WS_VCMPT)
#define Y WSP(WS_Y)
#define VST WSP(WS_VST)
#define VWT WSP(WS_VWT)
#define HN WSP(WS_HN)
#define ST WSP(WS_ST)
#define RS ((float*)(a.ws + WS_RS))
#define HB WSP(WS_HB)
    const int lo = a.ph_lo, hi = a.ph_hi;
#define PH(k) if (lo <= (k) && (k) < hi)
#define SEAM(k) if (lo <= (k) && (k) + 1 < hi && hi > 0) { if (a.ph_lo < 0) grid.sync();   xcd_barrier(xbar); }
    PH(0) {
        LAS float* scr = (LAS float*)(lds + wave * 8448);
        constexpr int I0 = 2048, I1 = 512, I2 = 1024, I3 = 512, I4 = 2816, I5 = 1408, I6 = 64, I7 = 2;
        constexpr int NIT = I0 + I1 + I2 + I3 + 2 * I4 + 2 * I5 + 2 * I6 + 2 * I7;
        for (int it = gw; it < NIT; it += ngw) {
            int r = it;
            if (r < I0) { transpose_item(a.in[4], 1024, EIN, EIN, W_EIN, 0, scr, r, lane); continue; } r -= I0;
            if (r < I1) { transpose_item(a.in[8], 1024, 1024, 1024, W_EOUT, 0, scr, r, lane); continue; } r -= I1;
            if (r < I2) { transpose_item(a.in[9], 1024, OIN, OINP, W_OIN, 0, scr, r, lane, a.in[1] + D); continue; } r -= I2;
            if (r < I3) { transpose_item(a.in[16], 1024, 1024, 1024, W_OOUT, 0, scr, r, lane); continue; } r -= I3;
            if (r < 2 * I4) { const int l = r / I4; transpose_item(a.in[17] + (size_t)l * D * 2 * FF, 1024, 2 * FF, 2 * FF, W_GU + (size_t)l * GU_STRIDE, 1, scr, r % I4, lane, a.in[2] + l * D); continue; } r -= 2 * I4;
            if (r < 2 * I5) { const int l = r / I5; transpose_item(a.in[18] + (size_t)l * FF * D, FF, 1024, 1024, W_DN + (size_t)l * DN_STRIDE, 0, scr, r % I5, lane); continue; } r -= 2 * I5;
            if (r < I6) { transpose_item(a.in[12], 2048, 64, 64, W1K, 0, scr, r, lane); continue; } r -= I6;
            if (r < I6) { transpose_item(a.in[14], 2048, 64, 64, W1V, 0, scr, r, lane); continue; } r -= I6;
            if (r < I7) { transpose_item(a.in[13], 64, 64, 64, W2K, 0, scr, r, lane); continue; } r -= I7;
            transpose_item(a.in[15], 64, 64, 64, W2V, 0, scr, r, lane);
        }
        norm_rows_bf16(a.in[0], a.in[1], HN, gw, ngw, lane);
    }
    SEAM(0);
    PH(1) { EpiStoreLA E{Y}; run_gemm(lds, HN, W_EIN, EIN, 1024, E); }
    SEAM(1);
    PH(2) { la_state_phase(Y, a.in[5], ST, DEC, lds); }
    SEAM(2);
    PH(3) { la_scan_phase(ST, DEC); }
    SEAM(3);
    PH(4) { la_out_phase(Y, a.in[5], ST, a.in[6], a.in[7], HN, lds); }
    SEAM(4);
    PH(5) { EpiResid E{a.in[0], a.out, HB, RS}; run_gemm(lds, HN, W_EOUT, 1024, 1024, E); }
    SEAM(5);
    PH(7) { EpiSwiglu E{Y, RS}; run_gemm(lds, HB, W_GU, 2 * FF, 1024, E); }
    SEAM(7);
    PH(8) { EpiResid E{a.out, a.out, HB, RS + 16 * M}; run_gemm(lds, Y, W_DN, 1024, FF, E); }
    SEAM(8);
    PH(10) { EpiStore E{Y, OINP, RS + 16 * M}; run_gemm(lds, HB, W_OIN, OINP, 1024, E); }
    SEAM(10);
    PH(11) { nsa_compress_phase(Y, a.in[10], a.in[11], W1K, W1V, W2K, W2V, KCMP, VCMPT, lds, gw, ngw, lane); nsa_vt_phase(Y, VST, VWT, gw, ngw, lane); }
    SEAM(11);
    PH(12) { nsa_attn_phase(Y, KCMP, VCMPT, VST, VWT, HN, lds); }
    SEAM(12);
    PH(13) { EpiResid E{a.out, a.out, HB, RS + 32 * M}; run_gemm(lds, HN, W_OOUT, 1024, 1024, E); }
    SEAM(13);
    PH(15) { EpiSwiglu E{Y, RS + 32 * M}; run_gemm(lds, HB, W_GU + GU_STRIDE, 2 * FF, 1024, E); }
    SEAM(15);
    PH(16) { EpiResid E{a.out, a.out, nullptr, nullptr}; run_gemm(lds, Y, W_DN + DN_STRIDE, 1024, FF, E); }
    SEAM(16);
    PH(17) { norm_rows_f32_inplace(a.out, a.in[3], gw, ngw, lane); }
#undef PH
#undef SEAM
}

extern "C" void kernel_launch(void* const* d_in, const int* in_sizes, int n_in, void* d_out, int out_size, void* d_ws, size_t ws_size, hipStream_t stream) {
    static int grid = 0;
    if (grid == 0) {
        if (n_in != 19 || in_sizes[0] != M * D || out_size != M * D || ws_size < WS_END) { fprintf(stderr, "kernel_launch: unexpected shapes (n_in %d, in0 %d, out %d, ws %zu)\n", n_in, n_in > 0 ? in_sizes[0] : -1, out_size, ws_size); grid = -1; return; }
        int dev = 0, cus = 0, per_cu = 0;
        (void)hipGetDevice(&dev); (void)hipDeviceGetAttribute(&cus, hipDeviceAttributeMultiprocessorCount, dev);
        if (hipFuncSetAttribute((const void*)mega, hipFuncAttributeMaxDynamicSharedMemorySize, LDS_BYTES) != hipSuccess) { fprintf(stderr, "kernel_launch: hipFuncSetAttribute failed\n"); grid = -1; return; }
        if (hipOccupancyMaxActiveBlocksPerMultiprocessor(&per_cu, (const void*)mega, 512, LDS_BYTES) != hipSuccess || per_cu < 1) { fprintf(stderr, "kernel_launch: occupancy query says %d\n", per_cu); per_cu = 1; }
        (void)hipGetLastError();
        grid = cus * 1;
    }
    if (grid < 0) return;
    if (hipMemsetAsync((char*)d_ws + WS_CTL, 0, CTL_BYTES, stream) != hipSuccess) { fprintf(stderr, "kernel_launch: memset failed\n"); return; }
    Args a{};
    for (int i = 0; i < 19; ++i) a.in[i] = (const float*)d_in[i];
    a.out = (float*)d_out; a.ws = (unsigned char*)d_ws; a.ph_lo = 0; a.ph_hi = N_PHASES;
    void* args[] = {&a};
    hipError_t e = hipLaunchCooperativeKernel((const void*)mega, dim3(grid), dim3(512), args, LDS_BYTES, stream);
    if (e != hipSuccess) fprintf(stderr, "kernel_launch: cooperative launch failed: %s (grid %d)\n", hipGetErrorString(e), grid);
#ifdef PROBE_PHASES
    { const int pp[] = {PROBE_PHASES};
      for (unsigned i = 0; i < sizeof(pp) / sizeof(pp[0]); ++i) { a.ph_lo = pp[i]; a.ph_hi = pp[i] + 1; (void)hipLaunchCooperativeKernel((const void*)mega, dim3(grid), dim3(512), args, LDS_BYTES, stream); } }
#endif
}
```

Baseline: 2.827 ms.

## Deepen NSA K/V pipeline, stage linear-attention loads through LDS, batch norm rows

The NSA selected and window branches go from a 2-slot to a 4-slot K/V ring and process tiles in pairs with one barrier per pair. The linear-attention state and output phases now fetch the next unit with coalesced vector loads into LDS and read columns back from it, replacing strided scalar global loads. The RMSNorm helpers load four rows before reducing them to expose more memory-level parallelism, and tile_probs is rewritten with scalar ops and compiler barriers. The debug repeat loops are removed and LDS grows to 160 KiB, which adds LDS pressure and barriers in exchange for the overlap.

```diff
diff --git a/kernel.hip b/kernel.hip
--- a/kernel.hip
+++ b/kernel.hip
@@ -176,7 +176,7 @@
 constexpr size_t WS_VST = 192 * MiB, WS_VWT = 200 * MiB, WS_HB = 240 * MiB;
 constexpr size_t WS_HN = 320 * MiB, WS_ST = 384 * MiB, WS_END = 512 * MiB;
 constexpr size_t GU_STRIDE = (size_t)2 * FF * D, DN_STRIDE = (size_t)D * FF;
-constexpr int LDS_BYTES = 147456;
+constexpr int LDS_BYTES = 163840;
 
 DI unsigned pk2(float lo, float hi) { f32x2 v = {lo, hi}; return __builtin_bit_cast(unsigned, __builtin_convertvector(v, bf16x2_t)); }
 DI bf16 f2bf(float f) { return (bf16)(pk2(f, 0.f) & 0xffffu); }
@@ -286,27 +286,41 @@
     f32x4 gv[4];
 #pragma unroll
     for (int j = 0; j < 4; ++j) gv[j] = *((const f32x4*)g + lane + 64 * j);
-    for (int m = gw; m < M; m += ngw) {
-        const f32x4* xr = (const f32x4*)(h + (size_t)m * D) + lane; f32x4 v[4]; float s = 0.f;
-#pragma unroll
-        for (int j = 0; j < 4; ++j) { v[j] = xr[64 * j]; s += (v[j].x * v[j].x + v[j].y * v[j].y) + (v[j].z * v[j].z + v[j].w * v[j].w); }
-        const float r = rsqrtf(wave_sum(s) * (1.f / D) + RMS_EPS);
-        u32x2* o8 = (u32x2*)(out + (size_t)m * D) + lane;
-#pragma unroll
-        for (int j = 0; j < 4; ++j) { u32x2 w; w.x = pk2(v[j].x * r * gv[j].x, v[j].y * r * gv[j].y); w.y = pk2(v[j].z * r * gv[j].z, v[j].w * r * gv[j].w); o8[64 * j] = w; }
+    for (int m0 = gw; m0 < M; m0 += 4 * ngw) {
+        f32x4 v[4][4];
+#pragma unroll
+        for (int r = 0; r < 4; ++r) { const int m = m0 + r * ngw < M ? m0 + r * ngw : m0; const f32x4* xr = (const f32x4*)(h + (size_t)m * D) + lane;
+#pragma unroll
+            for (int j = 0; j < 4; ++j) v[r][j] = xr[64 * j]; }
+#pragma unroll
+        for (int r = 0; r < 4; ++r) { const int m = m0 + r * ngw; float s = 0.f;
+#pragma unroll
+            for (int j = 0; j < 4; ++j) s += (v[r][j].x * v[r][j].x + v[r][j].y * v[r][j].y) + (v[r][j].z * v[r][j].z + v[r][j].w * v[r][j].w);
+            const float rr = rsqrtf(wave_sum(s) * (1.f / D) + RMS_EPS);
+            if (m < M) { u32x2* o8 = (u32x2*)(out + (size_t)m * D) + lane;
+#pragma unroll
+                for (int j = 0; j < 4; ++j) { u32x2 w; w.x = pk2(v[r][j].x * rr * gv[j].x, v[r][j].y * rr * gv[j].y); w.y = pk2(v[r][j].z * rr * gv[j].z, v[r][j].w * rr * gv[j].w); o8[64 * j] = w; } } }
     }
 }
 DI void norm_rows_f32_inplace(float* h, const float* g, int gw, int ngw, int lane) {
     f32x4 gv[4];
 #pragma unroll
     for (int j = 0; j < 4; ++j) gv[j] = *((const f32x4*)g + lane + 64 * j);
-    for (int m = gw; m < M; m += ngw) {
-        f32x4* xr = (f32x4*)(h + (size_t)m * D) + lane; f32x4 v[4]; float s = 0.f;
-#pragma unroll
-        for (int j = 0; j < 4; ++j) { v[j] = xr[64 * j]; s += (v[j].x * v[j].x + v[j].y * v[j].y) + (v[j].z * v[j].z + v[j].w * v[j].w); }
-        const float r = rsqrtf(wave_sum(s) * (1.f / D) + RMS_EPS);
-#pragma unroll
-        for (int j = 0; j < 4; ++j) { f32x4 o; o.x = v[j].x * r * gv[j].x; o.y = v[j].y * r * gv[j].y; o.z = v[j].z * r * gv[j].z; o.w = v[j].w * r * gv[j].w; xr[64 * j] = o; }
+    for (int m0 = gw; m0 < M; m0 += 4 * ngw) {
+        f32x4 v[4][4];
+#pragma unroll
+        for (int r = 0; r < 4; ++r) { const int m = m0 + r * ngw < M ? m0 + r * ngw : m0; const f32x4* xr = (const f32x4*)(h + (size_t)m * D) + lane;
+#pragma unroll
+            for (int j = 0; j < 4; ++j) v[r][j] = xr[64 * j]; }
+        asm volatile("" ::: "memory");
+#pragma unroll
+        for (int r = 0; r < 4; ++r) { const int m = m0 + r * ngw; float s = 0.f;
+#pragma unroll
+            for (int j = 0; j < 4; ++j) s += (v[r][j].x * v[r][j].x + v[r][j].y * v[r][j].y) + (v[r][j].z * v[r][j].z + v[r][j].w * v[r][j].w);
+            const float rr = rsqrtf(wave_sum(s) * (1.f / D) + RMS_EPS);
+            if (m < M) { f32x4* xo = (f32x4*)(h + (size_t)m * D) + lane;
+#pragma unroll
+                for (int j = 0; j < 4; ++j) { f32x4 o; o.x = v[r][j].x * rr * gv[j].x; o.y = v[r][j].y * rr * gv[j].y; o.z = v[r][j].z * rr * gv[j].z; o.w = v[r][j].w * rr * gv[j].w; xo[64 * j] = o; } } }
     }
 }
 typedef GAS unsigned gu32;
@@ -381,14 +395,9 @@
 constexpr int KT_LD = 72, QT_LD = 136;
 #define LA_BAR() do { asm volatile("s_waitcnt lgkmcnt(0)" ::: "memory"); __builtin_amdgcn_s_barrier(); asm volatile("" ::: "memory"); } while (0)
 struct LaRaw { unsigned f[16], qv[16], v[16]; float lba, lbb; };
-template <bool WANT_Q>
-DI void la_issue(const bf16* Y0, const float* lbraw, int unit, int d, int rg, LaRaw& R) {
-    const int hh = (unit >> 7) & 7;
-    const bf16* Yb = Y0 + ((size_t)unit << 15) + (16 * rg) * 128 + d;
-#pragma unroll
-    for (int e = 0; e < 16; ++e) { R.f[e] = Yb[8192 + e * 128]; if (WANT_Q) R.qv[e] = Yb[e * 128]; R.v[e] = Yb[16384 + e * 128]; }
-    const int li = (hh & 3) * 128 + d; R.lba = lbraw[li]; R.lbb = lbraw[512 + li];
-    asm volatile("" ::: "memory");
+DI void la_read_col(const LAS bf16* tile, int d, int rg, unsigned (&out)[16]) {
+#pragma unroll
+    for (int e = 0; e < 16; ++e) out[e] = tile[(16 * rg + e) * QT_LD + d];
 }
 template <bool WANT_Q>
 DI void la_math(const LaRaw& R, int hh, float (&fd)[16], float (&kk)[16], float (&qq)[16]) {
@@ -408,15 +417,26 @@
     dst[0] = (u32x4){R.v[0] | (R.v[1] << 16), R.v[2] | (R.v[3] << 16), R.v[4] | (R.v[5] << 16), R.v[6] | (R.v[7] << 16)};
     dst[1] = (u32x4){R.v[8] | (R.v[9] << 16), R.v[10] | (R.v[11] << 16), R.v[12] | (R.v[13] << 16), R.v[14] | (R.v[15] << 16)};
 }
+#define LA_CH_LDS(base, ch) ((LAS u32x4*)((base) + ((ch) >> 4) * QT_LD + ((ch) & 15) * 8))
 DI void la_state_phase(const bf16* Y0, const float* lbraw, bf16* ST, float* DEC, LAS unsigned char* lds) {
     LAS bf16* KT = (LAS bf16*)lds; LAS bf16* VT = KT + 128 * KT_LD; LAS float* tot = (LAS float*)(VT + 128 * KT_LD);
+    LAS bf16* RF = KT; LAS bf16* RV = VT;
     const int tid = threadIdx.x, lane = tid & 63, w = tid >> 6, l15 = lane & 15, q = lane >> 4, d = tid & 127, rg = tid >> 7;
-    LaRaw R;
-    if ((int)blockIdx.x < LA_UNITS) la_issue<false>(Y0, lbraw, blockIdx.x, d, rg, R);
+    u32x4 rf[2], rv[2]; float lba, lbb;
+#define A1_FETCH(un) { const bf16* yb_ = Y0 + ((size_t)(un) << 15); const int li_ = ((((un) >> 7) & 3) << 7) + d; \
+        _Pragma("unroll") for (int c_ = 0; c_ < 2; ++c_) { rf[c_] = *(const u32x4*)(yb_ + 8192 + (size_t)(tid + 512 * c_) * 8); rv[c_] = *(const u32x4*)(yb_ + 16384 + (size_t)(tid + 512 * c_) * 8); } \
+        lba = lbraw[li_]; lbb = lbraw[512 + li_]; asm volatile("" ::: "memory"); }
+#define A1_STORE() { _Pragma("unroll") for (int c_ = 0; c_ < 2; ++c_) { *LA_CH_LDS(RF, tid + 512 * c_) = rf[c_]; *LA_CH_LDS(RV, tid + 512 * c_) = rv[c_]; } }
+    A1_FETCH(blockIdx.x)
+    A1_STORE()
+    LaRaw R; R.lba = lba; R.lbb = lbb;
+    LA_BAR();
     for (int unit = blockIdx.x; unit < LA_UNITS; unit += gridDim.x) {
         const int hh = (unit >> 7) & 7;
+        { const int nx = unit + (int)gridDim.x, un = nx < LA_UNITS ? nx : unit; A1_FETCH(un) }
+        la_read_col(RF, d, rg, R.f); la_read_col(RV, d, rg, R.v);
+        LA_BAR();
         float fd[16], kk[16], qq[16];
-        LaRaw R2; { const int nx = unit + (int)gridDim.x; la_issue<false>(Y0, lbraw, nx < LA_UNITS ? nx : unit, d, rg, R2); }
         la_math<false>(R, hh, fd, kk, qq);
         float run = 1.f;
 #pragma unroll
@@ -444,9 +464,13 @@
         bf16* so = ST + (size_t)unit * 16384 + (16 * w + l15) * 128 + 4 * q;
 #pragma unroll
         for (int dt = 0; dt < 8; ++dt) { u32x2 o; o.x = pk2(acc[dt][0], acc[dt][1]); o.y = pk2(acc[dt][2], acc[dt][3]); *(u32x2*)(so + 16 * dt) = o; }
-        R = R2;
-        LA_BAR();
-    }
+        LA_BAR();
+        A1_STORE()
+        R.lba = lba; R.lbb = lbb;
+        LA_BAR();
+    }
+#undef A1_FETCH
+#undef A1_STORE
 }
 DI void la_scan_phase(bf16* ST, const float* DEC) {
     const int gid = blockIdx.x * 512 + threadIdx.x, nth = gridDim.x * 512;
@@ -469,32 +493,30 @@
     LAS float* tot = (LAS float*)(VT + 128 * KT_LD); LAS float* ssq = tot + 512; LAS float* gnl = ssq + 128;
     LAS bf16* SB = (LAS bf16*)(gnl + 256);
     LAS bf16* GB = SB + 128 * QT_LD;
+    LAS bf16* RQ = QT; LAS bf16* RF = K2; LAS bf16* RV = QS;
     const int tid = threadIdx.x, lane = tid & 63, w = tid >> 6, l15 = lane & 15, q = lane >> 4, d = tid & 127, rg = tid >> 7;
     const int it = w & 3, vh = w >> 2;
+    const int irow = 16 * it + l15;
     if (tid < 256) gnl[tid] = tid < 128 ? gh[tid] : gr[tid - 128];
-    __syncthreads();
-    const int irow = 16 * it + l15;
-    LaRaw R;
-    if ((int)blockIdx.x < LA_UNITS) la_issue<true>(Y0, lbraw, blockIdx.x, d, rg, R);
-    u32x4 s2[4], g2r[2];
-#define LA_FETCH_SG(un) { const bf16* sp_ = ST + ((size_t)(un) << 14); const bf16* gq_ = Y0 + ((size_t)(un) << 15) + 24576; \
+    u32x4 rr[6], s2[4], g2r[2]; float lba, lbb;
+#define A3_FETCH(un) { const bf16* yb_ = Y0 + ((size_t)(un) << 15); const bf16* sp_ = ST + ((size_t)(un) << 14); const int li_ = ((((un) >> 7) & 3) << 7) + d; \
+        _Pragma("unroll") for (int c_ = 0; c_ < 2; ++c_) { rr[c_] = *(const u32x4*)(yb_ + (size_t)(tid + 512 * c_) * 8); rr[2 + c_] = *(const u32x4*)(yb_ + 8192 + (size_t)(tid + 512 * c_) * 8); \
+            rr[4 + c_] = *(const u32x4*)(yb_ + 16384 + (size_t)(tid + 512 * c_) * 8); g2r[c_] = *(const u32x4*)(yb_ + 24576 + (size_t)(tid + 512 * c_) * 8); } \
         _Pragma("unroll") for (int c_ = 0; c_ < 4; ++c_) s2[c_] = *(const u32x4*)(sp_ + (size_t)(tid + 512 * c_) * 8); \
-        _Pragma("unroll") for (int c_ = 0; c_ < 2; ++c_) g2r[c_] = *(const u32x4*)(gq_ + (size_t)(tid + 512 * c_) * 8); asm volatile("" ::: "memory"); }
-#define LA_STORE_SG() { \
-        _Pragma("unroll") for (int c_ = 0; c_ < 4; ++c_) { const int ch_ = tid + 512 * c_; *(LAS u32x4*)(SB + (ch_ >> 4) * QT_LD + (ch_ & 15) * 8) = s2[c_]; } \
-        _Pragma("unroll") for (int c_ = 0; c_ < 2; ++c_) { const int ch_ = tid + 512 * c_; *(LAS u32x4*)(GB + (ch_ >> 4) * QT_LD + (ch_ & 15) * 8) = g2r[c_]; } }
-    LA_FETCH_SG(blockIdx.x)
-    LA_STORE_SG()
+        lba = lbraw[li_]; lbb = lbraw[512 + li_]; asm volatile("" ::: "memory"); }
+#define A3_STORE() { _Pragma("unroll") for (int c_ = 0; c_ < 2; ++c_) { const int ch_ = tid + 512 * c_; *LA_CH_LDS(RQ, ch_) = rr[c_]; *LA_CH_LDS(RF, ch_) = rr[2 + c_]; *LA_CH_LDS(RV, ch_) = rr[4 + c_]; *LA_CH_LDS(GB, ch_) = g2r[c_]; } \
+        _Pragma("unroll") for (int c_ = 0; c_ < 4; ++c_) *LA_CH_LDS(SB, tid + 512 * c_) = s2[c_]; }
+    A3_FETCH(blockIdx.x)
+    A3_STORE()
+    LaRaw R; R.lba = lba; R.lbb = lbb;
+    LA_BAR();
     for (int unit = blockIdx.x; unit < LA_UNITS; unit += gridDim.x) {
         const int b = unit >> 10, hh = (unit >> 7) & 7, n = unit & 127;
         const int row0 = b * T + n * 64;
+        { const int nx = unit + (int)gridDim.x, un = nx < LA_UNITS ? nx : unit; A3_FETCH(un) }
+        la_read_col(RQ, d, rg, R.qv); la_read_col(RF, d, rg, R.f); la_read_col(RV, d, rg, R.v);
+        LA_BAR();
         float fd[16], kk[16], qq[16];
-        LaRaw R2; { const int nx = unit + (int)gridDim.x, un = nx < LA_UNITS ? nx : unit; la_issue<true>(Y0, lbraw, un, d, rg, R2); LA_FETCH_SG(un) }
-#ifndef A3_REP
-#define A3_REP 1
-#endif
-#pragma unroll 1
-        for (int rep5_ = 0; rep5_ < A3_REP; ++rep5_) {
         la_math<true>(R, hh, fd, kk, qq);
         float run = 1.f;
 #pragma unroll
@@ -510,12 +532,6 @@
         for (int e = 0; e < 16; ++e) { const float P = pre * fd[e], qP = qq[e] * P; const int j = 16 * rg + e;
             QT[j * QT_LD + d] = f2bf(qP * iref); K2[j * QT_LD + d] = f2bf(kk[e] * ref * __builtin_amdgcn_rcpf(P)); QS[j * QT_LD + d] = f2bf(qP); }
         LA_BAR();
-        }
-#ifndef A3B_REP
-#define A3B_REP 1
-#endif
-#pragma unroll 1
-        for (int rep6_ = 0; rep6_ < A3B_REP; ++rep6_) {
         f32x4 at[4];
 #pragma unroll
         for (int jt = 0; jt < 4; ++jt) at[jt] = (f32x4){0.f, 0.f, 0.f, 0.f};
@@ -556,15 +572,13 @@
         for (int vt = 0; vt < 4; ++vt) { const int v0 = 64 * vh + 16 * vt + 4 * q; const f32x4 gv = *(const LAS f32x4*)(gn + v0); const u32x2 gw = *(const LAS u32x2*)(GB + irow * QT_LD + v0);
             u32x2 ow; ow.x = pk2(o[vt][0] * rs * gv.x * siluf_(bflo(gw.x)), o[vt][1] * rs * gv.y * siluf_(bfhi(gw.x)));
             ow.y = pk2(o[vt][2] * rs * gv.z * siluf_(bflo(gw.y)), o[vt][3] * rs * gv.w * siluf_(bfhi(gw.y))); *(u32x2*)(op + v0) = ow; }
-        if (A3B_REP > 1) LA_BAR();
-        }
-        LA_BAR();
-        LA_STORE_SG()
-        R = R2;
-        LA_BAR();
-    }
-#undef LA_FETCH_SG
-#undef LA_STORE_SG
+        LA_BAR();
+        A3_STORE()
+        R.lba = lba; R.lbb = lbb;
+        LA_BAR();
+    }
+#undef A3_FETCH
+#undef A3_STORE
 }
 constexpr int NC = 511, NCP = 512;
 DI void nsa_compress_phase(const bf16* Y1, const float* posk, const float* posv, const bf16* w1kT, const bf16* w1vT, const bf16* w2kT, const bf16* w2vT,
@@ -656,18 +670,21 @@
 }
 template <bool MASKED, int KS>
 DI float tile_probs(const f32x4 (&sc)[4], float (&p)[16], int d0, float slope2, unsigned lim, bool extra) {
-    const float A = -slope2 * (float)d0; f32x2 ps = {0.f, 0.f};
-    const f32x2 r01 = {0.f, slope2 * (float)KS}, r23 = {slope2 * (float)(2 * KS), slope2 * (float)(3 * KS)};
+    const float A = (MASKED || extra) ? -slope2 * (float)d0 : -INFINITY;
+    const float r1 = slope2 * (float)KS, r2 = slope2 * (float)(2 * KS), r3 = slope2 * (float)(3 * KS);
+    float psa = 0.f, psb = 0.f;
 #pragma unroll
     for (int x = 0; x < 4; ++x) { const float bx = slope2 * (float)(16 * KS * x) + A;
-        const f32x2 s01 = {sc[x][0], sc[x][1]}, s23 = {sc[x][2], sc[x][3]};
-        f32x2 v01 = s01 * C1 + (r01 + bx), v23 = s23 * C1 + (r23 + bx);
+        float v0 = sc[x][0] * C1 + bx, v1 = sc[x][1] * C1 + (bx + r1), v2 = sc[x][2] * C1 + (bx + r2), v3 = sc[x][3] * C1 + (bx + r3);
+        asm("" : "+v"(v0)); asm("" : "+v"(v1)); asm("" : "+v"(v2)); asm("" : "+v"(v3));
         if (MASKED) { const int kb = 16 * KS * x;
-            v01.x = (extra && ((unsigned)(d0 - kb) < lim)) ? v01.x : -INFINITY; v01.y = (extra && ((unsigned)(d0 - kb - KS) < lim)) ? v01.y : -INFINITY;
-            v23.x = (extra && ((unsigned)(d0 - kb - 2 * KS) < lim)) ? v23.x : -INFINITY; v23.y = (extra && ((unsigned)(d0 - kb - 3 * KS) < lim)) ? v23.y : -INFINITY; }
-        f32x2 p01, p23; p01.x = ex2(v01.x); p01.y = ex2(v01.y); p23.x = ex2(v23.x); p23.y = ex2(v23.y); ps += p01; ps += p23;
-        p[4 * x] = p01.x; p[4 * x + 1] = p01.y; p[4 * x + 2] = p23.x; p[4 * x + 3] = p23.y; }
-    return ps.x + ps.y;
+            v0 = (extra && ((unsigned)(d0 - kb) < lim)) ? v0 : -INFINITY; v1 = (extra && ((unsigned)(d0 - kb - KS) < lim)) ? v1 : -INFINITY;
+            v2 = (extra && ((unsigned)(d0 - kb - 2 * KS) < lim)) ? v2 : -INFINITY; v3 = (extra && ((unsigned)(d0 - kb - 3 * KS) < lim)) ? v3 : -INFINITY; }
+        float p0 = ex2(v0), p1 = ex2(v1), p2 = ex2(v2), p3 = ex2(v3);
+        asm("" : "+v"(p0)); asm("" : "+v"(p1)); asm("" : "+v"(p2)); asm("" : "+v"(p3));
+        psa += p0; psb += p1; psa += p2; psb += p3;
+        p[4 * x] = p0; p[4 * x + 1] = p1; p[4 * x + 2] = p2; p[4 * x + 3] = p3; }
+    return psa + psb;
 }
 template <bool MASKED>
 DI void tile_step(const LAS bf16* Kb, const LAS bf16* Vb, const bf16x8 (&qf)[2], f32x4 (&acc)[4], float& lp, int d0, float slope2, unsigned lim, bool extra, int l15, int q) {
@@ -677,17 +694,26 @@
 }
 DI void nsa_attn_phase(const bf16* Y1, const bf16* KCMP, const bf16* VCMPT, const bf16* VST, const bf16* VWT, bf16* MIX, LAS unsigned char* lds) {
     LAS bf16* KB0 = (LAS bf16*)lds;
-    LAS bf16* VB0 = KB0 + 2 * 64 * TL;
-    LAS float* slab = (LAS float*)(lds + 4 * 64 * TL * 2);
-    LAS float* pslc = slab + 8 * 16 * SLAB_LD;
-    LAS unsigned* selm = (LAS unsigned*)(pslc + 16 * 128);
-    LAS unsigned* uni = selm + 64;
-    LAS unsigned* blist = uni + 4;
+    LAS bf16* VB0 = KB0 + 4 * 64 * TL;
+    LAS float* slab = (LAS float*)(lds + 8 * 64 * TL * 2);
+    LAS unsigned* selm = (LAS unsigned*)(slab + 8 * 16 * SLAB_LD);
+    LAS unsigned* blist = selm + 64;
     LAS float* invl = (LAS float*)(blist + 132);
     const int tid = threadIdx.x, lane = tid & 63, w = tid >> 6, l15 = lane & 15, q = lane >> 4;
     LAS float* myslab = slab + w * 16 * SLAB_LD;
-#define KBUF(i) (KB0 + ((i) & 1) * 64 * TL)
-#define VBUF(i) (VB0 + ((i) & 1) * 64 * TL)
+#define KSLOT(i) (KB0 + ((i) & 3) * 64 * TL)
+#define VSLOT(i) (VB0 + ((i) & 3) * 64 * TL)
+#define PAIR_PIPE(n, FETCH, COMP1, COMP2) { \
+        FETCH(0, kr0, vr0) FETCH(1, kr1, vr1) tile_store(KSLOT(0), VSLOT(0), tid, kr0, vr0); tile_store(KSLOT(1), VSLOT(1), tid, kr1, vr1); \
+        FETCH(2, kr0, vr0) FETCH(3, kr1, vr1) \
+        LDS_BAR(); \
+        int i_ = 0; \
+        for (; i_ + 1 < (n); i_ += 2) { \
+            COMP2(i_, i_ + 1) \
+            tile_store(KSLOT(i_ + 2), VSLOT(i_ + 2), tid, kr0, vr0); tile_store(KSLOT(i_ + 3), VSLOT(i_ + 3), tid, kr1, vr1); \
+            FETCH(i_ + 4, kr0, vr0) FETCH(i_ + 5, kr1, vr1) \
+            LDS_BAR(); } \
+        if (i_ < (n)) { COMP1(i_) LDS_BAR(); } }
     for (int u = blockIdx.x; u < NB * 2 * (T / 16); u += gridDim.x) {
         const int b = u & 3, g = (u >> 2) & 1;
         int tile = u >> 3;
@@ -700,7 +726,7 @@
         const bf16* gl = Y1 + row * OINP + 1792 + h * 3;
         const float g0 = sigmoidf_(bf2f(gl[0])), g1 = sigmoidf_(bf2f(gl[1])), g2 = sigmoidf_(bf2f(gl[2]));
         f32x4 ot[4];
-        u32x4 kr, vr, kr2, vr2;
+        u32x4 kr0, vr0, kr1, vr1;
         {
             const bf16* kc = KCMP + (size_t)(b * 2 + g) * NCP * 64; const bf16* vct = VCMPT + (size_t)(b * 2 + g) * 64 * NCP;
             const int nst = tile >= 1 ? ((tile - 1) >> 6) + 1 : 0;
@@ -710,45 +736,31 @@
 #pragma unroll
             for (int dt = 0; dt < 4; ++dt) acc[dt] = (f32x4){0.f, 0.f, 0.f, 0.f};
             float inv = 0.f;
-            {
-#define CMP_FETCH(idx, KR, VR) { const int i_ = (idx) < nst ? (idx) : nst - 1; tile_fetch(kc + (size_t)(64 * i_) * 64, 64, vct + 64 * i_, NCP, tid, KR, VR); }
-#define CMP_COMPUTE(s, KB, VB) { \
-                    f32x4 sc[4]; tile_scores(KB, qf, l15, q, sc); \
-                    float sv[16]; \
-                    const int d0 = dc - 1024 * (s); \
-                    if (64 * (s) + 63 <= tile - 2) lp += tile_probs<false, 16>(sc, sv, d0, slope2, 0x7fffffffu, true); \
-                    else lp += tile_probs<true, 16>(sc, sv, d0, slope2, 0x7fffffffu, true); \
-                    _Pragma("unroll") for (int x = 0; x < 4; ++x) { const float hf_ = 0.5f * sv[4 * x + 3]; \
-                        const float up_ = __shfl(hf_, (lane + 48) & 63);     \
-                        myslab[l15 * SLAB_LD + 16 * (s) + 4 * x + q] = ((sv[4 * x] + sv[4 * x + 1]) + (sv[4 * x + 2] + hf_)) + (q > 0 ? up_ : carry); \
-                        carry = up_; } \
-                    tile_pv(VB, sv, acc, l15, q); }
-                if (nst > 0) {
-                    CMP_FETCH(0, kr, vr) tile_store(KBUF(0), VBUF(0), tid, kr, vr); CMP_FETCH(1, kr, vr)
-                    LDS_BAR();
-                    int s = 0;
-                    for (; s + 1 < nst; s += 2) {
-                        CMP_FETCH(s + 2, kr2, vr2) CMP_COMPUTE(s, KBUF(0), VBUF(0)) tile_store(KBUF(1), VBUF(1), tid, kr, vr); LDS_BAR();
-                        CMP_FETCH(s + 3, kr, vr) CMP_COMPUTE(s + 1, KBUF(1), VBUF(1)) tile_store(KBUF(0), VBUF(0), tid, kr2, vr2); LDS_BAR();
-                    }
-                    if (s < nst) { CMP_COMPUTE(s, KBUF(0), VBUF(0)) LDS_BAR(); }
-                }
+#define CMP_FETCH(idx, KR, VR) { const int i2_ = (idx) < nst ? (idx) : nst - 1; tile_fetch(kc + (size_t)(64 * i2_) * 64, 64, vct + 64 * i2_, NCP, tid, KR, VR); }
+#define CMP_COMP1(s) { \
+                f32x4 sc[4]; tile_scores(KSLOT(s), qf, l15, q, sc); \
+                float sv[16]; \
+                const int d0 = dc - 1024 * (s); \
+                if (64 * (s) + 63 <= tile - 2) lp += tile_probs<false, 16>(sc, sv, d0, slope2, 0x7fffffffu, true); \
+                else lp += tile_probs<true, 16>(sc, sv, d0, slope2, 0x7fffffffu, true); \
+                _Pragma("unroll") for (int x = 0; x < 4; ++x) { const float hf_ = 0.5f * sv[4 * x + 3]; \
+                    const float up_ = __shfl(hf_, (lane + 48) & 63);     \
+                    myslab[l15 * SLAB_LD + 16 * (s) + 4 * x + q] = ((sv[4 * x] + sv[4 * x + 1]) + (sv[4 * x + 2] + hf_)) + (q > 0 ? up_ : carry); \
+                    carry = up_; } \
+                tile_pv(VSLOT(s), sv, acc, l15, q); }
+#define CMP_COMP2(s, s2) { CMP_COMP1(s) CMP_COMP1(s2) }
+            if (nst > 0) PAIR_PIPE(nst, CMP_FETCH, CMP_COMP1, CMP_COMP2)
 #undef CMP_FETCH
-#undef CMP_COMPUTE
-                float l = lp; l += __shfl_xor(l, 16); l += __shfl_xor(l, 32); inv = l > 0.f ? 1.0f / l : 0.f;
-                if (q == 0) { invl[w * 16 + l15] = inv; myslab[l15 * SLAB_LD + 16 * nst] = carry; }
-            }
+#undef CMP_COMP1
+#undef CMP_COMP2
+            { float l = lp; l += __shfl_xor(l, 16); l += __shfl_xor(l, 32); inv = l > 0.f ? 1.0f / l : 0.f;
+              if (q == 0) { invl[w * 16 + l15] = inv; myslab[l15 * SLAB_LD + 16 * nst] = carry; } }
             const float gi = g0 * inv;
 #pragma unroll
             for (int dt = 0; dt < 4; ++dt) { ot[dt][0] = gi * acc[dt][0]; ot[dt][1] = gi * acc[dt][1]; ot[dt][2] = gi * acc[dt][2]; ot[dt][3] = gi * acc[dt][3]; }
         }
         LDS_BAR();
-#ifndef SELN_REP
-#define SELN_REP 1
-#endif
         unsigned u0 = 0, u1 = 0, u2 = 0, u3 = 0, am0 = 0, am1 = 0, am2 = 0, am3 = 0;
-#pragma unroll 1
-        for (int rep3_ = 0; rep3_ < SELN_REP; ++rep3_) {
         {
             const int tokA = 2 * w, tokB = 2 * w + 1;
             float sA0 = 0.f, sA1 = 0.f, sB0 = 0.f, sB1 = 0.f;
@@ -780,82 +792,67 @@
 #undef SEL_FINISH
         }
         LDS_BAR();
-        unsigned om = selm[lane], am = om;
-        om |= __shfl_xor(om, 4); om |= __shfl_xor(om, 8); om |= __shfl_xor(om, 16); om |= __shfl_xor(om, 32);
-        am &= __shfl_xor(am, 4); am &= __shfl_xor(am, 8); am &= __shfl_xor(am, 16); am &= __shfl_xor(am, 32);
-        u0 = __builtin_amdgcn_readlane(om, 0); u1 = __builtin_amdgcn_readlane(om, 1); u2 = __builtin_amdgcn_readlane(om, 2); u3 = __builtin_amdgcn_readlane(om, 3);
-        am0 = __builtin_amdgcn_readlane(am, 0); am1 = __builtin_amdgcn_readlane(am, 1); am2 = __builtin_amdgcn_readlane(am, 2); am3 = __builtin_amdgcn_readlane(am, 3);
-        if (tid < 128) { const int wd = tid >> 5, bt = tid & 31;
-            const unsigned uw = wd == 0 ? u0 : wd == 1 ? u1 : wd == 2 ? u2 : u3;
-            if ((uw >> bt) & 1u) { const int pos = (wd > 0 ? __popc(u0) : 0) + (wd > 1 ? __popc(u1) : 0) + (wd > 2 ? __popc(u2) : 0) + __popc(uw & ((1u << bt) - 1u)); blist[pos] = (unsigned)tid; } }
-        if (SELN_REP > 1) LDS_BAR();
+        {
+            unsigned om = selm[lane], am = om;
+            om |= __shfl_xor(om, 4); om |= __shfl_xor(om, 8); om |= __shfl_xor(om, 16); om |= __shfl_xor(om, 32);
+            am &= __shfl_xor(am, 4); am &= __shfl_xor(am, 8); am &= __shfl_xor(am, 16); am &= __shfl_xor(am, 32);
+            u0 = __builtin_amdgcn_readlane(om, 0); u1 = __builtin_amdgcn_readlane(om, 1); u2 = __builtin_amdgcn_readlane(om, 2); u3 = __builtin_amdgcn_readlane(om, 3);
+            am0 = __builtin_amdgcn_readlane(am, 0); am1 = __builtin_amdgcn_readlane(am, 1); am2 = __builtin_amdgcn_readlane(am, 2); am3 = __builtin_amdgcn_readlane(am, 3);
+            if (tid < 128) { const int wd = tid >> 5, bt = tid & 31;
+                const unsigned uw = wd == 0 ? u0 : wd == 1 ? u1 : wd == 2 ? u2 : u3;
+                if ((uw >> bt) & 1u) { const int pos = (wd > 0 ? __popc(u0) : 0) + (wd > 1 ? __popc(u1) : 0) + (wd > 2 ? __popc(u2) : 0) + __popc(uw & ((1u << bt) - 1u)); blist[pos] = (unsigned)tid; } }
         }
         const int nsel = __popc(u0) + __popc(u1) + __popc(u2) + __popc(u3);
         LDS_BAR();
-#ifndef SEL_REP
-#define SEL_REP 1
-#endif
-#pragma unroll 1
-        for (int rep2_ = 0; rep2_ < SEL_REP; ++rep2_) {
+        {
             const bf16* kb = Y1 + (size_t)b * T * OINP + 1280 + g * 64; const bf16* vt = VST + (size_t)(b * 2 + g) * 64 * T;
             float lp = 0.f; f32x4 acc[4];
 #pragma unroll
             for (int dt = 0; dt < 4; ++dt) acc[dt] = (f32x4){0.f, 0.f, 0.f, 0.f};
-#define SEL_FETCH(idx, KR, VR) { const int i_ = (idx) < nsel ? (idx) : nsel - 1; const int j_ = (int)__builtin_amdgcn_readfirstlane((int)blist[i_]); tile_fetch(kb + (size_t)(64 * j_) * OINP, OINP, vt + 64 * j_, T, tid, KR, VR); }
-#define SEL_COMPUTE(i, KB, VB) { \
+#define SEL_FETCH(idx, KR, VR) { const int i2_ = (idx) < nsel ? (idx) : nsel - 1; const int j2_ = (int)__builtin_amdgcn_readfirstlane((int)blist[i2_]); tile_fetch(kb + (size_t)(64 * j2_) * OINP, OINP, vt + 64 * j2_, T, tid, KR, VR); }
+#define SEL_PREP(i, j, selb, d0) \
                 const int j = (int)__builtin_amdgcn_readfirstlane((int)blist[i]); \
-                const int wd = j >> 5; const unsigned aw = wd == 0 ? am0 : wd == 1 ? am1 : wd == 2 ? am2 : am3; \
-                const int d0 = t - 64 * j - 4 * q; \
-                if (((aw >> (j & 31)) & 1u) && j < qblk) tile_step<false>(KB, VB, qf, acc, lp, d0, slope2, 0x7fffffffu, true, l15, q); \
-                else { const bool selb = (selm[l15 * 4 + wd] >> (j & 31)) & 1u; tile_step<true>(KB, VB, qf, acc, lp, d0, slope2, 0x7fffffffu, selb, l15, q); } }
-            {
-                SEL_FETCH(0, kr, vr) tile_store(KBUF(0), VBUF(0), tid, kr, vr); SEL_FETCH(1, kr, vr)
-                LDS_BAR();
-                int i = 0;
-                for (; i + 1 < nsel; i += 2) {
-                    SEL_FETCH(i + 2, kr2, vr2) SEL_COMPUTE(i, KBUF(0), VBUF(0)) tile_store(KBUF(1), VBUF(1), tid, kr, vr); LDS_BAR();
-                    SEL_FETCH(i + 3, kr, vr) SEL_COMPUTE(i + 1, KBUF(1), VBUF(1)) tile_store(KBUF(0), VBUF(0), tid, kr2, vr2); LDS_BAR();
-                }
-                if (i < nsel) { SEL_COMPUTE(i, KBUF(0), VBUF(0)) LDS_BAR(); }
-            }
+                const int wd##j = j >> 5; const unsigned aw##j = wd##j == 0 ? am0 : wd##j == 1 ? am1 : wd##j == 2 ? am2 : am3; \
+                const bool selb = (((aw##j >> (j & 31)) & 1u) != 0u) || (((selm[l15 * 4 + wd##j] >> (j & 31)) & 1u) != 0u); \
+                const int d0 = t - 64 * j - 4 * q;
+#define SEL_COMP1(i) { SEL_PREP(i, ja, sa_, da_) \
+                if (ja < qblk) tile_step<false>(KSLOT(i), VSLOT(i), qf, acc, lp, da_, slope2, 0x7fffffffu, sa_, l15, q);        \
+                else tile_step<true>(KSLOT(i), VSLOT(i), qf, acc, lp, da_, slope2, 0x7fffffffu, sa_, l15, q); }
+#define SEL_COMP2(i, i2) { SEL_PREP(i, ja, sa_, da_) SEL_PREP(i2, jb, sb_, db_) \
+                if (ja < qblk && jb < qblk) { tile_step<false>(KSLOT(i), VSLOT(i), qf, acc, lp, da_, slope2, 0x7fffffffu, sa_, l15, q); tile_step<false>(KSLOT(i2), VSLOT(i2), qf, acc, lp, db_, slope2, 0x7fffffffu, sb_, l15, q); } \
+                else { tile_step<true>(KSLOT(i), VSLOT(i), qf, acc, lp, da_, slope2, 0x7fffffffu, sa_, l15, q); tile_step<true>(KSLOT(i2), VSLOT(i2), qf, acc, lp, db_, slope2, 0x7fffffffu, sb_, l15, q); } }
+            PAIR_PIPE(nsel, SEL_FETCH, SEL_COMP1, SEL_COMP2)
 #undef SEL_FETCH
-#undef SEL_COMPUTE
+#undef SEL_PREP
+#undef SEL_COMP1
+#undef SEL_COMP2
             float l = lp; l += __shfl_xor(l, 16); l += __shfl_xor(l, 32);
-            const float sc = l > 0.f ? g1 * (1.0f / SEL_REP) / l : 0.f;
+            const float sc = l > 0.f ? g1 / l : 0.f;
 #pragma unroll
             for (int dt = 0; dt < 4; ++dt) { ot[dt][0] += sc * acc[dt][0]; ot[dt][1] += sc * acc[dt][1]; ot[dt][2] += sc * acc[dt][2]; ot[dt][3] += sc * acc[dt][3]; }
         }
-#ifndef WIN_REP
-#define WIN_REP 1
-#endif
-#pragma unroll 1
-        for (int rep_ = 0; rep_ < WIN_REP; ++rep_) {
+        {
             const bf16* kb = Y1 + (size_t)b * T * OINP + 1536 + g * 64; const bf16* vt = VWT + (size_t)(b * 2 + g) * 64 * T;
             float lp = 0.f; f32x4 acc[4];
 #pragma unroll
             for (int dt = 0; dt < 4; ++dt) acc[dt] = (f32x4){0.f, 0.f, 0.f, 0.f};
             int kstart = t0 - 511; kstart = kstart < 0 ? 0 : (kstart & ~63);
             const int nw = ((t0 + 15 - kstart) >> 6) + 1;
-#define WIN_FETCH(idx, KR, VR) { const int i_ = (idx) < nw ? (idx) : nw - 1; const int k_ = kstart + 64 * i_; tile_fetch(kb + (size_t)k_ * OINP, OINP, vt + k_, T, tid, KR, VR); }
-#define WIN_COMPUTE(i, KB, VB) { \
-                const int key0 = kstart + 64 * (i); \
-                const int d0 = t - key0 - 4 * q; \
-                if (key0 + 63 <= t0 && key0 >= t0 - 496) tile_step<false>(KB, VB, qf, acc, lp, d0, slope2, 512u, true, l15, q); \
-                else tile_step<true>(KB, VB, qf, acc, lp, d0, slope2, 512u, true, l15, q); }
-            {
-                WIN_FETCH(0, kr, vr) tile_store(KBUF(0), VBUF(0), tid, kr, vr); WIN_FETCH(1, kr, vr)
-                LDS_BAR();
-                int i = 0;
-                for (; i + 1 < nw; i += 2) {
-                    WIN_FETCH(i + 2, kr2, vr2) WIN_COMPUTE(i, KBUF(0), VBUF(0)) tile_store(KBUF(1), VBUF(1), tid, kr, vr); LDS_BAR();
-                    WIN_FETCH(i + 3, kr, vr) WIN_COMPUTE(i + 1, KBUF(1), VBUF(1)) tile_store(KBUF(0), VBUF(0), tid, kr2, vr2); LDS_BAR();
-                }
-                if (i < nw) { WIN_COMPUTE(i, KBUF(0), VBUF(0)) LDS_BAR(); }
-            }
+#define WIN_FETCH(idx, KR, VR) { const int i2_ = (idx) < nw ? (idx) : nw - 1; const int k2_ = kstart + 64 * i2_; tile_fetch(kb + (size_t)k2_ * OINP, OINP, vt + k2_, T, tid, KR, VR); }
+#define WIN_INT(i) ((kstart + 64 * (i)) + 63 <= t0 && (kstart + 64 * (i)) >= t0 - 496)
+#define WIN_COMP1(i) { const int d0_ = t - (kstart + 64 * (i)) - 4 * q; \
+                if (WIN_INT(i)) tile_step<false>(KSLOT(i), VSLOT(i), qf, acc, lp, d0_, slope2, 512u, true, l15, q); \
+                else tile_step<true>(KSLOT(i), VSLOT(i), qf, acc, lp, d0_, slope2, 512u, true, l15, q); }
+#define WIN_COMP2(i, i2) { const int da_ = t - (kstart + 64 * (i)) - 4 * q, db_ = da_ - 64; \
+                if (WIN_INT(i) && WIN_INT(i2)) { tile_step<false>(KSLOT(i), VSLOT(i), qf, acc, lp, da_, slope2, 512u, true, l15, q); tile_step<false>(KSLOT(i2), VSLOT(i2), qf, acc, lp, db_, slope2, 512u, true, l15, q); } \
+                else { tile_step<true>(KSLOT(i), VSLOT(i), qf, acc, lp, da_, slope2, 512u, true, l15, q); tile_step<true>(KSLOT(i2), VSLOT(i2), qf, acc, lp, db_, slope2, 512u, true, l15, q); } }
+            PAIR_PIPE(nw, WIN_FETCH, WIN_COMP1, WIN_COMP2)
 #undef WIN_FETCH
-#undef WIN_COMPUTE
+#undef WIN_INT
+#undef WIN_COMP1
+#undef WIN_COMP2
             float l = lp; l += __shfl_xor(l, 16); l += __shfl_xor(l, 32);
-            const float sc = l > 0.f ? g2 * (1.0f / WIN_REP) / l : 0.f;
+            const float sc = l > 0.f ? g2 / l : 0.f;
 #pragma unroll
             for (int dt = 0; dt < 4; ++dt) { ot[dt][0] += sc * acc[dt][0]; ot[dt][1] += sc * acc[dt][1]; ot[dt][2] += sc * acc[dt][2]; ot[dt][3] += sc * acc[dt][3]; }
         }
@@ -863,8 +860,9 @@
 #pragma unroll
         for (int dt = 0; dt < 4; ++dt) { u32x2 ow; ow.x = pk2(ot[dt][0], ot[dt][1]); ow.y = pk2(ot[dt][2], ot[dt][3]); *(u32x2*)(op + 16 * dt) = ow; }
     }
-#undef KBUF
-#undef VBUF
+#undef KSLOT
+#undef VSLOT
+#undef PAIR_PIPE
 }
 struct Args { const float* in[19]; float* out; unsigned char* ws; int ph_lo, ph_hi; };
 constexpr int N_PHASES = 18;
@@ -877,7 +875,7 @@
     extern __shared__ __attribute__((aligned(16))) unsigned char lds_raw[];
     LAS unsigned char* lds = (LAS unsigned char*)lds_raw;
     cg::grid_group grid = cg::this_grid();
-    volatile LAS unsigned* bst = (volatile LAS unsigned*)(lds + 147456 - 64);
+    volatile LAS unsigned* bst = (volatile LAS unsigned*)(lds + LDS_BYTES - 64);
     if (threadIdx.x < 2) bst[threadIdx.x] = 0u;
     __syncthreads();
     XcdBarrier xbar = xcd_barrier_post((unsigned*)(a.ws + WS_CTL), bst);
```

After: 2.781 ms. No clear change (-1.6%).
